# Optimization experiments

Hardware: AMD Instinct MI355X
Metric: run time of the kernel (lower is better)

The kernel has to match this reference:

```python
"""Two-layer hybrid streaming-encoder trunk (chunk-causal, CHUNK = 64 frames).

Layer 0 (even): RMSNorm -> ONE combined input projection whose columns are split
  between mixer A (gMLP chunked spatial gating, 4 head groups, 128-position blocks,
  block lower-triangular at 64-frame chunk granularity) and mixer B (multi-scale
  trailing mean pooling minus identity, 4 channel groups with windows 2/4/8/16)
  -> concat -> ONE output projection -> residual; RMSNorm -> SwiGLU FFN -> residual.
Layer 1 (odd): RMSNorm -> ONE combined input projection split between mixer C
  (Conformer conv module: GLU -> causal depthwise conv width 31 -> LayerNorm -> swish)
  and mixer D (short gated conv: B * conv3(C * x)) -> concat -> ONE output projection
  -> residual; RMSNorm -> SwiGLU FFN -> residual.
Final RMSNorm.

Input  x: (BATCH, SEQ, D_MODEL) float32.   Output: (BATCH, SEQ, D_MODEL).
"""
import jax, jax.numpy as jnp
from jax import lax

D_MODEL = 1024
BATCH = 4
SEQ = 8192
DEPTH = 2

CHUNK = 64
N_EVEN = (DEPTH + 1) // 2
N_ODD = DEPTH // 2

A_WIDTH = D_MODEL // 2
A_HEADS = 4
A_HEAD_DIM = A_WIDTH // A_HEADS
A_BLOCK = 128
B_WIDTH = D_MODEL // 2
POOL_WINDOWS = (2, 4, 8, 16)
B_GROUPS = len(POOL_WINDOWS)
B_GROUP_DIM = B_WIDTH // B_GROUPS
EVEN_IN = 2 * A_WIDTH + B_WIDTH
EVEN_MIX = A_WIDTH + B_WIDTH

C_WIDTH = D_MODEL // 2
C_KERNEL = 31
D_WIDTH = D_MODEL // 2
D_KERNEL = 3
ODD_IN = 2 * C_WIDTH + 3 * D_WIDTH
ODD_MIX = C_WIDTH + D_WIDTH

D_FF = -(-8 * D_MODEL // (3 * 256)) * 256
EPS = 1e-6


def rmsnorm(x, g):
    xf = x.astype(jnp.float32)
    y = xf * lax.rsqrt(jnp.mean(xf * xf, axis=-1, keepdims=True) + EPS)
    return (y * g.astype(jnp.float32)).astype(x.dtype)


def layernorm(x, g, b):
    xf = x.astype(jnp.float32)
    mu = jnp.mean(xf, axis=-1, keepdims=True)
    var = jnp.mean(jnp.square(xf - mu), axis=-1, keepdims=True)
    y = (xf - mu) * lax.rsqrt(var + EPS)
    return (y * g.astype(jnp.float32) + b.astype(jnp.float32)).astype(x.dtype)


def causal_depthwise_conv(x, w):
    k, c = w.shape
    return lax.conv_general_dilated(
        x, w[:, None, :].astype(x.dtype), window_strides=(1,), padding=[(k - 1, 0)],
        dimension_numbers=("NWC", "WIO", "NWC"), feature_group_count=c)


def mixer_a(u, v, w_s, b_s, ln_g, ln_b):
    bsz, s, _ = u.shape
    v = layernorm(v, ln_g, ln_b).reshape(bsz, s // A_BLOCK, A_BLOCK, A_HEADS, A_HEAD_DIM)
    pos = jnp.arange(A_BLOCK)
    mask = (pos[:, None] // CHUNK) >= (pos[None, :] // CHUNK)
    w = jnp.where(mask[None], w_s, jnp.zeros_like(w_s))
    sv = jnp.einsum("hij,bnjhd->bnihd", w, v) + b_s.T[None, None, :, :, None]
    return u * sv.reshape(bsz, s, A_WIDTH)


def mixer_b(x, w_pool, scale):
    bsz, s, _ = x.shape
    xf = x.astype(jnp.float32)
    csum = jnp.cumsum(xf, axis=1)
    t = jnp.arange(s)
    outs = []
    for gi, win in enumerate(POOL_WINDOWS):
        sl = slice(gi * B_GROUP_DIM, (gi + 1) * B_GROUP_DIM)
        cg = csum[..., sl]
        shifted = jnp.pad(cg, ((0, 0), (win, 0), (0, 0)))[:, :s]
        cnt = jnp.minimum(t + 1, win).astype(jnp.float32)[None, :, None]
        outs.append((cg - shifted) / cnt - xf[..., sl])
    pooled = jnp.stack(outs, axis=2).astype(x.dtype)
    y = jnp.einsum("bsgc,gcd->bsgd", pooled, w_pool).reshape(bsz, s, B_WIDTH)
    return y * scale


def mixer_c(a, g, w_dw, b_dw, ln_g, ln_b):
    h = a * jax.nn.sigmoid(g)
    h = causal_depthwise_conv(h, w_dw) + b_dw
    h = layernorm(h, ln_g, ln_b)
    return jax.nn.silu(h)


def mixer_d(bg, cg, xin, w_dw):
    return bg * causal_depthwise_conv(cg * xin, w_dw)


def swiglu(h, wg, wu, wd):
    return (jax.nn.silu(h @ wg) * (h @ wu)) @ wd


def setup_inputs(seed: int = 0) -> dict:
    key = jax.random.key(seed)
    ks = jax.random.split(key, 24)
    f = jnp.float32

    def nrm(k, shape, fan_in):
        return jax.random.normal(k, shape, f) * (fan_in ** -0.5)

    def gain(k, shape):
        return jnp.ones(shape, f) + 0.02 * jax.random.normal(k, shape, f)

    def small(k, shape):
        return 0.02 * jax.random.normal(k, shape, f)

    return {
        "x": jax.random.normal(ks[0], (BATCH, SEQ, D_MODEL), f),
        "even_w_in": nrm(ks[1], (N_EVEN, D_MODEL, EVEN_IN), D_MODEL),
        "even_w_out": nrm(ks[2], (N_EVEN, EVEN_MIX, D_MODEL), EVEN_MIX),
        "a_w_s": nrm(ks[3], (N_EVEN, A_HEADS, A_BLOCK, A_BLOCK), A_BLOCK),
        "a_b_s": gain(ks[4], (N_EVEN, A_HEADS, A_BLOCK)),
        "a_ln_g": gain(ks[5], (N_EVEN, A_WIDTH)),
        "a_ln_b": small(ks[6], (N_EVEN, A_WIDTH)),
        "b_w_pool": nrm(ks[7], (N_EVEN, B_GROUPS, B_GROUP_DIM, B_GROUP_DIM), B_GROUP_DIM),
        "b_scale": gain(ks[8], (N_EVEN, B_WIDTH)),
        "odd_w_in": nrm(ks[9], (N_ODD, D_MODEL, ODD_IN), D_MODEL),
        "odd_w_out": nrm(ks[10], (N_ODD, ODD_MIX, D_MODEL), ODD_MIX),
        "c_w_dw": nrm(ks[11], (N_ODD, C_KERNEL, C_WIDTH), C_KERNEL),
        "c_b_dw": small(ks[12], (N_ODD, C_WIDTH)),
        "c_ln_g": gain(ks[13], (N_ODD, C_WIDTH)),
        "c_ln_b": small(ks[14], (N_ODD, C_WIDTH)),
        "d_w_dw": nrm(ks[15], (N_ODD, D_KERNEL, D_WIDTH), D_KERNEL),
        "norm_mix_g": gain(ks[16], (DEPTH, D_MODEL)),
        "norm_ffn_g": gain(ks[17], (DEPTH, D_MODEL)),
        "ffn_w_gate": nrm(ks[18], (DEPTH, D_MODEL, D_FF), D_MODEL),
        "ffn_w_up": nrm(ks[19], (DEPTH, D_MODEL, D_FF), D_MODEL),
        "ffn_w_down": nrm(ks[20], (DEPTH, D_FF, D_MODEL), D_FF),
        "final_norm_g": gain(ks[21], (D_MODEL,)),
    }


def reference(x, even_w_in, even_w_out, a_w_s, a_b_s, a_ln_g, a_ln_b, b_w_pool, b_scale,
              odd_w_in, odd_w_out, c_w_dw, c_b_dw, c_ln_g, c_ln_b, d_w_dw,
              norm_mix_g, norm_ffn_g, ffn_w_gate, ffn_w_up, ffn_w_down, final_norm_g):
    h = x
    for layer in range(DEPTH):
        hn = rmsnorm(h, norm_mix_g[layer])
        if layer % 2 == 0:
            e = layer // 2
            z = hn @ even_w_in[e]
            za = jax.nn.gelu(z[..., :2 * A_WIDTH])
            u, v = za[..., :A_WIDTH], za[..., A_WIDTH:]
            zb = z[..., 2 * A_WIDTH:]
            ya = mixer_a(u, v, a_w_s[e], a_b_s[e], a_ln_g[e], a_ln_b[e])
            yb = mixer_b(zb, b_w_pool[e], b_scale[e])
            h = h + jnp.concatenate([ya, yb], axis=-1) @ even_w_out[e]
        else:
            o = layer // 2
            z = hn @ odd_w_in[o]
            ca = z[..., :C_WIDTH]
            cgt = z[..., C_WIDTH:2 * C_WIDTH]
            off = 2 * C_WIDTH
            dbg = z[..., off:off + D_WIDTH]
            dcg = z[..., off + D_WIDTH:off + 2 * D_WIDTH]
            dxin = z[..., off + 2 * D_WIDTH:]
            yc = mixer_c(ca, cgt, c_w_dw[o], c_b_dw[o], c_ln_g[o], c_ln_b[o])
            yd = mixer_d(dbg, dcg, dxin, d_w_dw[o])
            h = h + jnp.concatenate([yc, yd], axis=-1) @ odd_w_out[o]
        h = h + swiglu(rmsnorm(h, norm_ffn_g[layer]), ffn_w_gate[layer], ffn_w_up[layer],
                       ffn_w_down[layer])
    return rmsnorm(h, final_norm_g)
```

## Files before the change

### kernel.hip

```cpp
#include <hip/hip_runtime.h>
#include <hip/hip_cooperative_groups.h>
#include <cstdio>
#include <cstdint>
namespace cg = cooperative_groups;

#ifndef MK_PER_PHASE
#define MK_PER_PHASE 0
#endif

#ifndef PROBE_DUP
#define PROBE_DUP 0
#endif

#define LAS __attribute__((address_space(3)))
typedef unsigned short bf16_t;
typedef short bf16x8 __attribute__((ext_vector_type(8)));
typedef short s16x4 __attribute__((ext_vector_type(4)));
typedef float f32x4 __attribute__((ext_vector_type(4)));
typedef float f32x2 __attribute__((ext_vector_type(2)));
typedef unsigned u32x4 __attribute__((ext_vector_type(4)));
typedef unsigned u32x2 __attribute__((ext_vector_type(2)));

constexpr int M_TOK = 32768, D = 1024, SEQ = 8192;
constexpr int EVEN_IN = 1536, ODD_IN = 2560, DFF = 2816, GU = 2 * DFF;
constexpr float EPS = 1e-6f;
constexpr int NWAVES = 8, NTHREADS = 512;

constexpr size_t MiB = 1u << 20;
constexpr size_t WS_CTL = 0, CTL_BYTES = 1 * MiB;
constexpr size_t WS_WIN0 = 2 * MiB, WS_WOUT0 = 5 * MiB, WS_WGU0 = 7 * MiB, WS_WDN0 = 18 * MiB;
constexpr size_t WS_WIN1 = 24 * MiB, WS_WOUT1 = 29 * MiB, WS_WGU1 = 31 * MiB, WS_WDN1 = 42 * MiB;
constexpr size_t WS_WS = 48 * MiB, WS_WP = 49 * MiB;
constexpr size_t WS_SS = 50 * MiB;
constexpr size_t WS_XB = 64 * MiB;
constexpr size_t WS_Y = 128 * MiB;
constexpr size_t WS_Z = 192 * MiB;
constexpr size_t WS_END = 368 * MiB;

constexpr int LDS_BYTES = 147456;
constexpr int LDS_MISC_OFF = LDS_BYTES - 256;
constexpr int CW_BAR = 4096;
#ifndef USE_CG_SYNC
#define USE_CG_SYNC 0
#endif

__device__ __forceinline__ unsigned cvt_pk_bf16(float lo, float hi) { unsigned r; asm volatile("v_cvt_pk_bf16_f32 %0, %1, %2" : "=v"(r) : "v"(lo), "v"(hi)); return r; }
__device__ __forceinline__ float bf_lo(unsigned u) { return __uint_as_float(u << 16); }
__device__ __forceinline__ float bf_hi(unsigned u) { return __uint_as_float(u & 0xffff0000u); }
__device__ __forceinline__ float wave_sum(float v) {
#pragma unroll
    for (int o = 1; o < 64; o <<= 1) v += __shfl_xor(v, o);
    return v;
}
__device__ __forceinline__ float sigmoid_f(float x) { return __builtin_amdgcn_rcpf(1.0f + __expf(-x)); }
__device__ __forceinline__ float silu_f(float x) { return x * sigmoid_f(x); }
__device__ __forceinline__ float gelu_tanh_f(float x) { const float u = 0.7978845608028654f * (x + 0.044715f * x * x * x); return x * sigmoid_f(2.0f * u); }
__device__ __forceinline__ void unpack8(const u32x4 r, float (&v)[8]) {
    v[0] = bf_lo(r.x); v[1] = bf_hi(r.x); v[2] = bf_lo(r.y); v[3] = bf_hi(r.y); v[4] = bf_lo(r.z); v[5] = bf_hi(r.z); v[6] = bf_lo(r.w); v[7] = bf_hi(r.w);
}
__device__ __forceinline__ u32x4 pack8(const float (&v)[8]) {
    u32x4 r; r.x = cvt_pk_bf16(v[0], v[1]); r.y = cvt_pk_bf16(v[2], v[3]); r.z = cvt_pk_bf16(v[4], v[5]); r.w = cvt_pk_bf16(v[6], v[7]); return r;
}
__device__ __forceinline__ float row_rstd(const float* ss, int row) {
    const f32x4* p = (const f32x4*)(ss + (size_t)row * 16);
    const f32x4 a = p[0], b = p[1], c = p[2], d = p[3];
    const f32x4 s = (a + b) + (c + d);
    return rsqrtf(((s.x + s.y) + (s.z + s.w)) * (1.0f / 1024.0f) + EPS);
}


typedef __attribute__((address_space(1))) unsigned gu32;
#define XB_TMO      128
#define XB_XCNT(j)  (256  + 64 * (j))
#define XB_XSUB(j)  (1280 + 64 * (j))
#define XB_XGEN(j)  (2304 + 64 * (j))
#define XB_TOP      3328
#define XB_TOPGEN   3392
#define XCD_BAR_WORDS 3456
#define XB_SPIN_CAP (1u << 18)
__device__ __forceinline__ unsigned xb_ld(unsigned* p)              { return __hip_atomic_load(p, __ATOMIC_RELAXED, __HIP_MEMORY_SCOPE_AGENT); }
__device__ __forceinline__ unsigned xb_add(unsigned* p, unsigned v) { return __hip_atomic_fetch_add(p, v, __ATOMIC_RELAXED, __HIP_MEMORY_SCOPE_AGENT); }
__device__ __forceinline__ unsigned xb_xcc_id() { return (unsigned)__builtin_amdgcn_s_getreg((3 << 11) | 20) & 0xFu; }
#define XB_SPIN(cond, bar) do { unsigned _sp = 0; while (cond) { __builtin_amdgcn_s_sleep(1); \
    if ((++_sp & 255u) == 0u) { if (xb_ld(&(bar)[XB_TMO])) break; if (_sp > XB_SPIN_CAP) { atomicAdd(&(bar)[XB_TMO], 1u); break; } } } } while (0)
struct XcdBarrier { unsigned* bar; unsigned x; volatile LAS unsigned* st; };
__device__ __forceinline__ XcdBarrier xcd_barrier_post(unsigned* bar, volatile LAS unsigned* st) {
    XcdBarrier b; b.bar = bar; b.x = xb_xcc_id(); b.st = st;
    if (threadIdx.x == 0) (void)xb_add(&bar[XB_XCNT(b.x)], 1u);
    return b;
}
__device__ __forceinline__ void xcd_barrier_complete(unsigned* bar, unsigned x, unsigned& nloc, unsigned& nx) {
    const unsigned G = gridDim.x * gridDim.y * gridDim.z;
    unsigned sum, cnt, mine, sp = 0u;
    for (;;) {
        sum = 0u; cnt = 0u; mine = 0u;
#pragma unroll
        for (unsigned j = 0; j < 16; ++j) { const unsigned c = xb_ld(&bar[XB_XCNT(j)]); sum += c; cnt += (c > 0u) ? 1u : 0u; mine = (j == x) ? c : mine; }
        if (sum == G) break;
        __builtin_amdgcn_s_sleep(1);
        if ((++sp & 255u) == 0u) { if (xb_ld(&bar[XB_TMO])) break; if (sp > XB_SPIN_CAP) { atomicAdd(&bar[XB_TMO], 1u); break; } }
    }
    nloc = mine > 0u ? mine : 1u; nx = cnt > 0u ? cnt : 1u;
}
__device__ __forceinline__ void xcd_barrier(const XcdBarrier& b) {
    asm volatile("s_waitcnt vmcnt(0)" ::: "memory");
    __syncthreads();
    if (threadIdx.x == 0) {
        unsigned* bar = b.bar;
        __builtin_amdgcn_s_waitcnt(0);
        unsigned nloc = b.st[0], nx = b.st[1];
        if (nloc == 0u) { xcd_barrier_complete(bar, b.x, nloc, nx); b.st[0] = nloc; b.st[1] = nx; }
        const unsigned old = xb_add(&bar[XB_XSUB(b.x)], 1u);
        const unsigned gen = old / nloc;
        if (old + 1u == (gen + 1u) * nloc) {
            __builtin_amdgcn_fence(__ATOMIC_RELEASE, "agent");
            asm volatile("s_waitcnt vmcnt(0)" ::: "memory");
            const unsigned og = xb_add(&bar[XB_TOP], 1u);
            const unsigned tg = og / nx;
            if (og + 1u == (tg + 1u) * nx) xb_add(&bar[XB_TOPGEN], 1u);
            else XB_SPIN(xb_ld(&bar[XB_TOPGEN]) == tg, bar);
            __builtin_amdgcn_fence(__ATOMIC_ACQUIRE, "agent");
            xb_add(&bar[XB_XGEN(b.x)], 1u);
            asm volatile("s_waitcnt vmcnt(0)" ::: "memory");
        } else {
            XB_SPIN(xb_ld(&bar[XB_XGEN(b.x)]) == gen, bar);
            __builtin_amdgcn_fence(__ATOMIC_ACQUIRE, "agent");
            asm volatile("s_waitcnt vmcnt(0)" ::: "memory");
        }
    }
    __syncthreads();
}

__device__ __forceinline__ float row_sumsq_part(const float* ss, int row, int fq) { const f32x4 a = *(const f32x4*)(ss + (size_t)row * 16 + 4 * fq); return (a.x + a.y) + (a.z + a.w); }
__device__ __forceinline__ float rstd_from_part(float p) { p += __shfl_xor(p, 16); p += __shfl_xor(p, 32); return rsqrtf(p * (1.0f / 1024.0f) + EPS); }

namespace pg8 {
constexpr int BM = 256, BK = 64, HALF = 128, HTB = HALF * BK * 2, STAGE_BYTES = 8 * HTB, NXCD = 8, WGM = 8;
__device__ __forceinline__ int lds_byte(int r, int c) { const int st = (r >> 4) * 2 + (c >> 5), rr = r & 15, cc = c & 31, ob = rr * 64 + cc * 2; return st * 1024 + (ob ^ (((ob >> 9) & 1) << 5)); }
__device__ __forceinline__ void stage_rc(int b, int& R, int& C) { const int st = b / 1024, sb = b % 1024, swz = sb ^ (((sb >> 9) & 1) << 5); R = (st >> 1) * 16 + swz / 64; C = (st & 1) * 32 + (swz % 64) / 2; }
__device__ __forceinline__ int perm32(int rho) { const int n = rho >> 4, i = rho & 15; return 8 * (i >> 2) + 4 * n + (i & 3); }

struct Unit { int pm, pn; };
struct Gemm { const bf16_t* A; const bf16_t* Bt; int M, N, K; };

struct StaticOrder {
    int nM, nN, nwg, G, c;
    __device__ void init(int M, int N, int G_, int c_) { nM = M / BM; nN = N / BM; nwg = nM * nN; G = G_; c = c_; }
    __device__ bool next(int i, Unit& u) const {
        const long L = (long)i * G + c; if (L >= nwg) return false;
        int wgid = (int)L; { const int q = nwg / NXCD, r = nwg % NXCD, xcd = wgid % NXCD, off = wgid / NXCD; wgid = (xcd < r ? xcd * (q + 1) : r * (q + 1) + (xcd - r) * q) + off; }
        const int nig = WGM * nN, gid = wgid / nig, fm = gid * WGM, gsz = (nM - fm) < WGM ? (nM - fm) : WGM;
        u.pm = fm + ((wgid % nig) % gsz); u.pn = (wgid % nig) / gsz; return true;
    }
};

struct EpiScaleBf16 {
    static constexpr bool PERM = true;
    bf16_t* O; int ldc; const float* ss; int gelu_tiles;
    __device__ __forceinline__ void operator()(const f32x4 (&acc)[2][2][4][2], const Unit& u, int wr, int wc, int fr, int fq) const {
        const int row0 = u.pm * BM + wr * 64 + fr, col0 = u.pn * BM + wc * 32 + 8 * fq;
        const bool act = u.pn < gelu_tiles;
        float part[2][4];
#pragma unroll
        for (int ai = 0; ai < 2; ++ai)
#pragma unroll
            for (int m = 0; m < 4; ++m) part[ai][m] = row_sumsq_part(ss, row0 + ai * HALF + m * 16, fq);
#pragma unroll
        for (int ai = 0; ai < 2; ++ai)
#pragma unroll
            for (int m = 0; m < 4; ++m) {
                const int row = row0 + ai * HALF + m * 16; const float rs = rstd_from_part(part[ai][m]);
                bf16_t* rowp = O + (size_t)row * ldc + col0;
#pragma unroll
                for (int bj = 0; bj < 2; ++bj) {
                    f32x4 v0 = acc[ai][bj][m][0] * rs, v1 = acc[ai][bj][m][1] * rs;
                    if (act) {
#pragma unroll
                        for (int j = 0; j < 4; ++j) { v0[j] = gelu_tanh_f(v0[j]); v1[j] = gelu_tanh_f(v1[j]); }
                    }
                    u32x4 w; w.x = cvt_pk_bf16(v0[0], v0[1]); w.y = cvt_pk_bf16(v0[2], v0[3]); w.z = cvt_pk_bf16(v1[0], v1[1]); w.w = cvt_pk_bf16(v1[2], v1[3]);
                    *(u32x4*)(rowp + bj * HALF) = w;
                }
            }
    }
};
struct EpiSwiGLU {
    static constexpr bool PERM = true;
    bf16_t* O; const float* ss;
    __device__ __forceinline__ void operator()(const f32x4 (&acc)[2][2][4][2], const Unit& u, int wr, int wc, int fr, int fq) const {
        const int row0 = u.pm * BM + wr * 64 + fr, f0 = u.pn * HALF + wc * 32 + 8 * fq;
        float part[2][4];
#pragma unroll
        for (int ai = 0; ai < 2; ++ai)
#pragma unroll
            for (int m = 0; m < 4; ++m) part[ai][m] = row_sumsq_part(ss, row0 + ai * HALF + m * 16, fq);
#pragma unroll
        for (int ai = 0; ai < 2; ++ai)
#pragma unroll
            for (int m = 0; m < 4; ++m) {
                const int row = row0 + ai * HALF + m * 16; const float rs = rstd_from_part(part[ai][m]);
                const f32x4 g0 = acc[ai][0][m][0] * rs, g1 = acc[ai][0][m][1] * rs, u0 = acc[ai][1][m][0] * rs, u1 = acc[ai][1][m][1] * rs;
                f32x4 a0, a1;
#pragma unroll
                for (int j = 0; j < 4; ++j) { a0[j] = silu_f(g0[j]) * u0[j]; a1[j] = silu_f(g1[j]) * u1[j]; }
                u32x4 w; w.x = cvt_pk_bf16(a0[0], a0[1]); w.y = cvt_pk_bf16(a0[2], a0[3]); w.z = cvt_pk_bf16(a1[0], a1[1]); w.w = cvt_pk_bf16(a1[2], a1[3]);
                *(u32x4*)(O + (size_t)row * DFF + f0) = w;
            }
    }
};
struct EpiResid {
    static constexpr bool PERM = true;
    bf16_t* xb; float* ss;
    __device__ __forceinline__ void operator()(const f32x4 (&acc)[2][2][4][2], const Unit& u, int wr, int wc, int fr, int fq) const {
        const int row0 = u.pm * BM + wr * 64 + fr, col0 = u.pn * BM + wc * 32 + 8 * fq;
#pragma unroll
        for (int ai = 0; ai < 2; ++ai) {
            u32x4 rv[4][2];
#pragma unroll
            for (int m = 0; m < 4; ++m)
#pragma unroll
                for (int bj = 0; bj < 2; ++bj) rv[m][bj] = *(const u32x4*)(xb + (size_t)(row0 + ai * HALF + m * 16) * D + col0 + bj * HALF);
#pragma unroll
            for (int m = 0; m < 4; ++m) {
                const int row = row0 + ai * HALF + m * 16; float q = 0.f;
#pragma unroll
                for (int bj = 0; bj < 2; ++bj) {
                    float r[8]; unpack8(rv[m][bj], r);
                    const f32x4 a0 = acc[ai][bj][m][0], a1 = acc[ai][bj][m][1];
                    float h[8];
#pragma unroll
                    for (int j = 0; j < 4; ++j) { h[j] = r[j] + a0[j]; h[4 + j] = r[4 + j] + a1[j]; }
#pragma unroll
                    for (int j = 0; j < 8; ++j) q += h[j] * h[j];
                    *(u32x4*)(xb + (size_t)row * D + col0 + bj * HALF) = pack8(h);
                }
                q += __shfl_xor(q, 16); q += __shfl_xor(q, 32);
                if (fq == 0) ss[(size_t)row * 16 + u.pn * 4 + wc] = q;
            }
            asm volatile("" ::: "memory");
        }
    }
};

template <class Epi, bool ALIGN_EPI, bool SP2>
__device__ __forceinline__ void gemm_phase(LAS unsigned char* lds, const Gemm g, const StaticOrder& S, const Epi& E) {
    int tid_ = threadIdx.x; asm volatile("" : "+v"(tid_));
    const int tid = tid_, wid = __builtin_amdgcn_readfirstlane(tid >> 6), lane = tid & 63, wr = wid >> 2, wc = wid & 3, fr = lane & 15, fq = lane >> 4;
    const int K = g.K, nt = K / BK;
    unsigned voffA[2], voffB[2];
#pragma unroll
    for (int i = 0; i < 2; ++i) { int R, C; stage_rc(tid * 16 + i * 8192, R, C); const int Rb = Epi::PERM ? ((R & ~31) + perm32(R & 31)) : R;
        voffA[i] = (unsigned)(R * K + C) * 2u; voffB[i] = (unsigned)(Rb * K + C) * 2u; }
    const size_t kstep = (size_t)(BK * 2);
    const size_t hstep = (size_t)HALF * K * 2;
    const size_t tstep = 2 * hstep;
    const unsigned ldsw = (unsigned)wid * 1024u;
    const int aoff = lds_byte(wr * 64 + fr, fq * 8), boff = lds_byte(wc * 32 + fr, fq * 8);
#define PG8_SA(b, h) (((b) * 2 + (h)) * HTB)
#define PG8_SB(b, h) ((4 + (b) * 2 + (h)) * HTB)
#define PG8_STAGE(bufoff, gbase, voff) do { _Pragma("unroll") for (int _i = 0; _i < 2; ++_i) \
        __builtin_amdgcn_global_load_lds((const unsigned*)((const char*)(gbase) + (voff)[_i]), (LAS unsigned*)(lds + (bufoff) + ldsw + _i * 8192), 16, 0, 0); } while (0)
#define PG8_LDA(dst, b, h) do { _Pragma("unroll") for (int m = 0; m < 4; ++m) _Pragma("unroll") for (int k = 0; k < 2; ++k) dst[m][k] = *(const LAS bf16x8*)(lds + PG8_SA(b, h) + aoff + m * 2048 + k * 1024); } while (0)
#define PG8_LDB(dst, b, h) do { _Pragma("unroll") for (int n = 0; n < 2; ++n) _Pragma("unroll") for (int k = 0; k < 2; ++k) dst[n][k] = *(const LAS bf16x8*)(lds + PG8_SB(b, h) + boff + n * 2048 + k * 1024); } while (0)
#define PG8_MMA(ai, bj, At, Bt) do { __builtin_amdgcn_s_setprio(1); _Pragma("unroll") for (int m = 0; m < 4; ++m) _Pragma("unroll") for (int n = 0; n < 2; ++n) _Pragma("unroll") for (int k = 0; k < 2; ++k) \
        acc[ai][bj][m][n] = __builtin_amdgcn_mfma_f32_16x16x32_bf16(Bt[n][k], At[m][k], acc[ai][bj][m][n], 0, 0, 0); __builtin_amdgcn_s_setprio(0); } while (0)
#define PG8_WAIT_V(n) asm volatile("s_waitcnt vmcnt(" #n ")" ::: "memory")
#define PG8_WAIT_L(n) asm volatile("s_waitcnt lgkmcnt(" #n ")" ::: "memory")
#define PG8_BAR __builtin_amdgcn_s_barrier()
#define PG8_SCHED __builtin_amdgcn_sched_barrier(0)
    Unit cur, nxt; int ui = 0;
    if (!S.next(0, cur)) return;
    f32x4 acc[2][2][4][2];
#pragma unroll
    for (int a = 0; a < 2; ++a)
#pragma unroll
        for (int b = 0; b < 2; ++b)
#pragma unroll
            for (int m = 0; m < 4; ++m)
#pragma unroll
                for (int n = 0; n < 2; ++n) acc[a][b][m][n] = (f32x4){0.f, 0.f, 0.f, 0.f};
    bf16x8 At[4][2], B0[2][2], B1[2][2];
    const char* cA = (const char*)g.A + (size_t)cur.pm * tstep; const char* cB = (const char*)g.Bt + (size_t)cur.pn * tstep;
    if constexpr (SP2) {
        PG8_STAGE(PG8_SB(0, 0), cB, voffB); PG8_STAGE(PG8_SB(0, 1), cB + hstep, voffB); PG8_STAGE(PG8_SA(0, 0), cA, voffA); PG8_STAGE(PG8_SA(0, 1), cA + hstep, voffA);
        if (wr == 1) PG8_BAR;
        PG8_WAIT_V(2); PG8_BAR;
        PG8_STAGE(PG8_SB(1, 0), cB + kstep, voffB); PG8_STAGE(PG8_SA(1, 0), cA + kstep, voffA); PG8_STAGE(PG8_SB(1, 1), cB + hstep + kstep, voffB);
        PG8_WAIT_V(6); PG8_BAR;
    } else {
        PG8_STAGE(PG8_SB(0, 0), cB, voffB); PG8_STAGE(PG8_SA(0, 0), cA, voffA); PG8_STAGE(PG8_SB(0, 1), cB + hstep, voffB); PG8_STAGE(PG8_SA(0, 1), cA + hstep, voffA);
        if (wr == 1) PG8_BAR;
        PG8_WAIT_V(4); PG8_BAR;
        PG8_STAGE(PG8_SB(1, 0), cB + kstep, voffB); PG8_STAGE(PG8_SA(1, 0), cA + kstep, voffA); PG8_STAGE(PG8_SB(1, 1), cB + hstep + kstep, voffB);
        PG8_WAIT_V(6); PG8_BAR;
    }
    for (;;) {
        const bool has_next = S.next(ui + 1, nxt);
        const char* nA = has_next ? (const char*)g.A + (size_t)nxt.pm * tstep : cA; const char* nB = has_next ? (const char*)g.Bt + (size_t)nxt.pn * tstep : cB;
        for (int t = 0; t < nt; t += 2) {
            const bool last = (t == nt - 2);
            const char* a1 = cA + (size_t)(t + 1) * kstep;
            const char* a2 = last ? nA : cA + (size_t)(t + 2) * kstep; const char* b2 = last ? nB : cB + (size_t)(t + 2) * kstep;
            const char* a3 = a2 + kstep; const char* b3 = b2 + kstep;
            if constexpr (SP2) {
            PG8_LDB(B0, 0, 0); PG8_LDB(B1, 0, 1); PG8_SCHED; PG8_LDA(At, 0, 0); PG8_STAGE(PG8_SA(1, 1), a1 + hstep, voffA);
            PG8_WAIT_V(8); PG8_WAIT_L(0); PG8_BAR; PG8_MMA(0, 0, At, B0); PG8_MMA(0, 1, At, B1); PG8_BAR; PG8_SCHED;
            PG8_LDA(At, 0, 1); PG8_STAGE(PG8_SB(0, 0), b2, voffB); PG8_STAGE(PG8_SB(0, 1), b2 + hstep, voffB); PG8_STAGE(PG8_SA(0, 0), a2, voffA);
            PG8_WAIT_V(8); PG8_WAIT_L(0); PG8_BAR; PG8_MMA(1, 0, At, B0); PG8_MMA(1, 1, At, B1); PG8_BAR; PG8_SCHED;
            PG8_LDB(B0, 1, 0); PG8_LDB(B1, 1, 1); PG8_SCHED; PG8_LDA(At, 1, 0); PG8_STAGE(PG8_SA(0, 1), a2 + hstep, voffA);
            PG8_WAIT_V(8); PG8_WAIT_L(0); PG8_BAR; PG8_MMA(0, 0, At, B0); PG8_MMA(0, 1, At, B1); PG8_BAR; PG8_SCHED;
            PG8_LDA(At, 1, 1); PG8_STAGE(PG8_SB(1, 0), b3, voffB); PG8_STAGE(PG8_SB(1, 1), b3 + hstep, voffB); PG8_STAGE(PG8_SA(1, 0), a3, voffA);
            PG8_WAIT_V(8); PG8_WAIT_L(0); PG8_BAR; PG8_MMA(1, 0, At, B0); PG8_MMA(1, 1, At, B1); PG8_BAR; PG8_SCHED;
            } else {
            PG8_LDB(B0, 0, 0); PG8_SCHED; PG8_LDA(At, 0, 0); PG8_STAGE(PG8_SA(1, 1), a1 + hstep, voffA);
            PG8_WAIT_L(8); PG8_BAR; PG8_WAIT_L(0); PG8_MMA(0, 0, At, B0); PG8_BAR; PG8_SCHED;
            PG8_LDB(B1, 0, 1); PG8_STAGE(PG8_SB(0, 0), b2, voffB);
            PG8_BAR; PG8_WAIT_L(0); PG8_MMA(0, 1, At, B1); PG8_BAR;
            PG8_LDA(At, 0, 1); PG8_STAGE(PG8_SA(0, 0), a2, voffA);
            PG8_BAR; PG8_WAIT_L(0); PG8_MMA(1, 0, At, B0); PG8_BAR; PG8_SCHED;
            PG8_STAGE(PG8_SB(0, 1), b2 + hstep, voffB);
            PG8_WAIT_V(6); PG8_BAR; PG8_MMA(1, 1, At, B1); PG8_BAR;
            PG8_LDB(B0, 1, 0); PG8_SCHED; PG8_LDA(At, 1, 0); PG8_STAGE(PG8_SA(0, 1), a2 + hstep, voffA);
            PG8_WAIT_L(8); PG8_BAR; PG8_WAIT_L(0); PG8_MMA(0, 0, At, B0); PG8_BAR; PG8_SCHED;
            PG8_LDB(B1, 1, 1); PG8_STAGE(PG8_SB(1, 0), b3, voffB);
            PG8_BAR; PG8_WAIT_L(0); PG8_MMA(0, 1, At, B1); PG8_BAR;
            PG8_LDA(At, 1, 1); PG8_STAGE(PG8_SA(1, 0), a3, voffA);
            PG8_BAR; PG8_WAIT_L(0); PG8_MMA(1, 0, At, B0); PG8_BAR; PG8_SCHED;
            PG8_STAGE(PG8_SB(1, 1), b3 + hstep, voffB);
            PG8_WAIT_V(6); PG8_BAR; PG8_MMA(1, 1, At, B1); PG8_BAR;
            }
        }
        if constexpr (ALIGN_EPI) { if (wr == 0) PG8_BAR; }
        E(acc, cur, wr, wc, fr, fq);
        if (!has_next) break;
#pragma unroll
        for (int a = 0; a < 2; ++a)
#pragma unroll
            for (int b = 0; b < 2; ++b)
#pragma unroll
                for (int m = 0; m < 4; ++m)
#pragma unroll
                    for (int n = 0; n < 2; ++n) acc[a][b][m][n] = (f32x4){0.f, 0.f, 0.f, 0.f};
        cur = nxt; cA = nA; cB = nB; ++ui;
        if constexpr (ALIGN_EPI) { if (wr == 1) PG8_BAR; }
    }
    PG8_WAIT_V(0);
    if constexpr (!ALIGN_EPI) { if (wr == 0) PG8_BAR; }
    PG8_BAR;
#undef PG8_SA
#undef PG8_SB
#undef PG8_STAGE
#undef PG8_LDA
#undef PG8_LDB
#undef PG8_MMA
#undef PG8_WAIT_V
#undef PG8_WAIT_L
#undef PG8_BAR
#undef PG8_SCHED
}
}

struct Args {
    const float* x; const float* even_w_in; const float* even_w_out; const float* a_w_s; const float* a_b_s; const float* a_ln_g; const float* a_ln_b;
    const float* b_w_pool; const float* b_scale; const float* odd_w_in; const float* odd_w_out; const float* c_w_dw; const float* c_b_dw; const float* c_ln_g; const float* c_ln_b;
    const float* d_w_dw; const float* norm_mix_g; const float* norm_ffn_g; const float* ffn_w_gate; const float* ffn_w_up; const float* ffn_w_down; const float* final_norm_g;
    float* out; unsigned char* ws; int ph_lo, ph_hi;
};

__device__ __forceinline__ void p0_transpose_item(const float* W, int K, int N, bf16_t* WT, int grp, int gstride, int goff, const float* gk, LAS float* scr, int item, int lane) {
    const int nblk = N / 32, kb = item / nblk, nb = item % nblk, k0 = 64 * kb, n0 = 32 * nb;
#pragma unroll 8
    for (int i = 0; i < 32; ++i) { const int kk = 2 * i + (lane >> 5); float v = W[(size_t)(k0 + kk) * N + n0 + (lane & 31)]; if (gk) v *= gk[k0 + kk]; scr[kk * 33 + (lane & 31)] = v; }
    asm volatile("s_waitcnt lgkmcnt(0)" ::: "memory");
    const int c = lane & 7;
    const int drow0 = (n0 / grp) * gstride + goff + (n0 % grp);
#pragma unroll
    for (int j = 0; j < 4; ++j) { const int n = (lane >> 3) + 8 * j; const LAS float* s = scr + (8 * c) * 33 + n;
        u32x4 o; o.x = cvt_pk_bf16(s[0 * 33], s[1 * 33]); o.y = cvt_pk_bf16(s[2 * 33], s[3 * 33]); o.z = cvt_pk_bf16(s[4 * 33], s[5 * 33]); o.w = cvt_pk_bf16(s[6 * 33], s[7 * 33]);
        *(u32x4*)(WT + (size_t)(drow0 + n) * K + k0 + 8 * c) = o; }
    asm volatile("s_waitcnt lgkmcnt(0)" ::: "memory");
}

__device__ __forceinline__ void p0_prologue(const Args& A, LAS unsigned char* lds, int vcu, int G) {
    int tid_ = threadIdx.x; asm volatile("" : "+v"(tid_));
    const int tid = tid_, lane = tid & 63, wave = __builtin_amdgcn_readfirstlane(tid >> 6);
    LAS float* scr = (LAS float*)(lds + wave * 16384);
    const int gw = vcu * NWAVES + wave, NGW = G * NWAVES;
    unsigned char* ws = A.ws;
    constexpr int I_IN0 = 16 * (EVEN_IN / 32), I_OUT = 16 * (D / 32), I_FF = 16 * (DFF / 32), I_DN = (DFF / 64) * (D / 32), I_IN1 = 16 * (ODD_IN / 32), I_WP = 2 * 4;
    constexpr int PER_LAYER_FFN = 2 * I_FF + I_DN;
    constexpr int NITEMS = I_IN0 + I_OUT + I_IN1 + I_OUT + 2 * PER_LAYER_FFN + 4 * I_WP;
    for (int it = gw; it < NITEMS; it += NGW) {
        int r = it;
        if (r < I_IN0) { p0_transpose_item(A.even_w_in, D, EVEN_IN, (bf16_t*)(ws + WS_WIN0), EVEN_IN, 0, 0, A.norm_mix_g, scr, r, lane); continue; } r -= I_IN0;
        if (r < I_OUT) { p0_transpose_item(A.even_w_out, D, D, (bf16_t*)(ws + WS_WOUT0), D, 0, 0, nullptr, scr, r, lane); continue; } r -= I_OUT;
        if (r < I_IN1) { p0_transpose_item(A.odd_w_in, D, ODD_IN, (bf16_t*)(ws + WS_WIN1), ODD_IN, 0, 0, A.norm_mix_g + D, scr, r, lane); continue; } r -= I_IN1;
        if (r < I_OUT) { p0_transpose_item(A.odd_w_out, D, D, (bf16_t*)(ws + WS_WOUT1), D, 0, 0, nullptr, scr, r, lane); continue; } r -= I_OUT;
        if (r < 2 * PER_LAYER_FFN) {
            const int layer = r / PER_LAYER_FFN; r -= layer * PER_LAYER_FFN;
            bf16_t* wgu = (bf16_t*)(ws + (layer ? WS_WGU1 : WS_WGU0)); bf16_t* wdn = (bf16_t*)(ws + (layer ? WS_WDN1 : WS_WDN0));
            const float* gk = A.norm_ffn_g + layer * D;
            if (r < I_FF) { p0_transpose_item(A.ffn_w_gate + (size_t)layer * D * DFF, D, DFF, wgu, 128, 256, 0, gk, scr, r, lane); continue; } r -= I_FF;
            if (r < I_FF) { p0_transpose_item(A.ffn_w_up + (size_t)layer * D * DFF, D, DFF, wgu, 128, 256, 128, gk, scr, r, lane); continue; } r -= I_FF;
            p0_transpose_item(A.ffn_w_down + (size_t)layer * DFF * D, DFF, D, wdn, D, 0, 0, nullptr, scr, r, lane); continue;
        }
        r -= 2 * PER_LAYER_FFN;
        { const int g = r / I_WP; r -= g * I_WP;
          p0_transpose_item(A.b_w_pool + (size_t)g * 128 * 128, 128, 128, (bf16_t*)(ws + WS_WP) + (size_t)g * 128 * 128, 128, 0, 0, nullptr, scr, r, lane); }
    }
    { bf16_t* wm = (bf16_t*)(ws + WS_WS);
      for (int e = (vcu * NTHREADS + tid) * 2; e < 4 * 128 * 128; e += G * NTHREADS * 2) {
          const int i = (e >> 7) & 127, j = e & 127; const bool keep = (i >> 6) >= (j >> 6);
          const float a = keep ? A.a_w_s[e] : 0.f, b = keep ? A.a_w_s[e + 1] : 0.f;
          *(unsigned*)(wm + e) = cvt_pk_bf16(a, b); } }
    { bf16_t* xb = (bf16_t*)(ws + WS_XB); float* ss = (float*)(ws + WS_SS);
      for (int m = gw; m < M_TOK; m += NGW) {
          const f32x4* xr = (const f32x4*)(A.x + (size_t)m * D) + lane; f32x4 v[4]; float s = 0.f;
#pragma unroll
          for (int j = 0; j < 4; ++j) { v[j] = xr[64 * j]; s += (v[j].x * v[j].x + v[j].y * v[j].y) + (v[j].z * v[j].z + v[j].w * v[j].w); }
          s = wave_sum(s);
          u32x2* o8 = (u32x2*)(xb + (size_t)m * D) + lane;
#pragma unroll
          for (int j = 0; j < 4; ++j) { u32x2 w; w.x = cvt_pk_bf16(v[j].x, v[j].y); w.y = cvt_pk_bf16(v[j].z, v[j].w); o8[64 * j] = w; }
          if (lane < 4) { f32x4 t = (f32x4){0.f, 0.f, 0.f, 0.f}; if (lane == 0) t.x = s; *((f32x4*)(ss + (size_t)m * 16) + lane) = t; }
      } }
}

constexpr int VN_STRIDE = 1056;
__device__ __forceinline__ void mixer_even(const Args& A, LAS unsigned char* lds, int vcu, int G) {
    int tid_ = threadIdx.x; asm volatile("" : "+v"(tid_));
    const int tid = tid_, lane = tid & 63, w = __builtin_amdgcn_readfirstlane(tid >> 6), fr = lane & 15, fq = lane >> 4;
    const bf16_t* Z = (const bf16_t*)(A.ws + WS_Z); bf16_t* Y = (bf16_t*)(A.ws + WS_Y);
    const bf16_t* Wm = (const bf16_t*)(A.ws + WS_WS); const bf16_t* WpT = (const bf16_t*)(A.ws + WS_WP);
    for (int blk = vcu; blk < M_TOK / 128; blk += G) {
        const int row_base = blk * 128;
        {
            float lg[8], lb[8];
            { const f32x4 g0 = *(const f32x4*)(A.a_ln_g + 8 * lane), g1 = *(const f32x4*)(A.a_ln_g + 8 * lane + 4), b0 = *(const f32x4*)(A.a_ln_b + 8 * lane), b1 = *(const f32x4*)(A.a_ln_b + 8 * lane + 4);
#pragma unroll
              for (int j = 0; j < 4; ++j) { lg[j] = g0[j]; lg[4 + j] = g1[j]; lb[j] = b0[j]; lb[4 + j] = b1[j]; } }
#pragma unroll 4
            for (int tt = 0; tt < 16; ++tt) {
                const int tok = 16 * w + tt; const size_t row = (size_t)(row_base + tok);
                const u32x4 raw = *(const u32x4*)(Z + row * EVEN_IN + 512 + 8 * lane);
                float v[8]; unpack8(raw, v);
                float s = ((v[0] + v[1]) + (v[2] + v[3])) + ((v[4] + v[5]) + (v[6] + v[7]));
                const float mu = wave_sum(s) * (1.0f / 512.0f);
                float q = 0.f;
#pragma unroll
                for (int j = 0; j < 8; ++j) { v[j] -= mu; q += v[j] * v[j]; }
                const float rstd = rsqrtf(wave_sum(q) * (1.0f / 512.0f) + EPS);
#pragma unroll
                for (int j = 0; j < 8; ++j) v[j] = v[j] * rstd * lg[j] + lb[j];
                *(LAS u32x4*)(lds + tok * VN_STRIDE + lane * 16) = pack8(v);
            }
        }
        __syncthreads();
        {
            const int h = w >> 1, dh = w & 1;
            const int q4 = (lane >> 2) & 3, p4 = lane & 3;
            const LAS unsigned char* vbase = lds + (4 * fq + q4) * VN_STRIDE + (h * 128 + dh * 64 + 4 * p4) * 2;
#pragma unroll
            for (int mh = 0; mh < 2; ++mh) {
                f32x4 acc[4][4];
#pragma unroll
                for (int m = 0; m < 4; ++m)
#pragma unroll
                    for (int n = 0; n < 4; ++n) acc[m][n] = (f32x4){0.f, 0.f, 0.f, 0.f};
#pragma unroll
                for (int ks = 0; ks < 4; ++ks) {
                    if (mh == 0 && ks >= 2) continue;
                    bf16x8 vf[4];
#pragma unroll
                    for (int n = 0; n < 4; ++n) {
                        const s16x4 lo = __builtin_amdgcn_ds_read_tr16_b64_v4i16((LAS s16x4*)(vbase + (ks * 32) * VN_STRIDE + n * 32));
                        const s16x4 hi = __builtin_amdgcn_ds_read_tr16_b64_v4i16((LAS s16x4*)(vbase + (ks * 32 + 16) * VN_STRIDE + n * 32));
                        vf[n] = (bf16x8){lo.x, lo.y, lo.z, lo.w, hi.x, hi.y, hi.z, hi.w};
                    }
#pragma unroll
                    for (int m = 0; m < 4; ++m) {
                        const bf16_t* wp = Wm + ((size_t)(h * 128 + (4 * mh + m) * 16 + fr) * 128 + ks * 32 + 4 * fq);
                        const u32x2 wlo = *(const u32x2*)wp, whi = *(const u32x2*)(wp + 16);
                        union { u32x4 u; bf16x8 b; } wf; wf.u = (u32x4){wlo.x, wlo.y, whi.x, whi.y};
#pragma unroll
                        for (int n = 0; n < 4; ++n) acc[m][n] = __builtin_amdgcn_mfma_f32_16x16x32_bf16(vf[n], wf.b, acc[m][n], 0, 0, 0);
                    }
                }
#pragma unroll
                for (int m = 0; m < 4; ++m) {
                    const int i = (4 * mh + m) * 16 + fr; const float bs = A.a_b_s[h * 128 + i]; const size_t row = (size_t)(row_base + i);
#pragma unroll
                    for (int n = 0; n < 4; ++n) {
                        const int d = h * 128 + dh * 64 + n * 16 + 4 * fq;
                        const u32x2 ur = *(const u32x2*)(Z + row * EVEN_IN + d);
                        const f32x4 sv = acc[m][n];
                        u32x2 o; o.x = cvt_pk_bf16(bf_lo(ur.x) * (sv.x + bs), bf_hi(ur.x) * (sv.y + bs)); o.y = cvt_pk_bf16(bf_lo(ur.y) * (sv.z + bs), bf_hi(ur.y) * (sv.w + bs));
                        *(u32x2*)(Y + row * D + d) = o;
                    }
                }
            }
        }
        {
            const int tok = 16 * w + fr; const int row = row_base + tok; const int pos = row & (SEQ - 1);
#pragma unroll 1
            for (int g = 0; g < 4; ++g) {
                const int win = 2 << g;
                const int cnt = (pos + 1 < win) ? pos + 1 : win; const float inv = 1.0f / (float)cnt;
                f32x4 acc[8];
#pragma unroll
                for (int n = 0; n < 8; ++n) acc[n] = (f32x4){0.f, 0.f, 0.f, 0.f};
#pragma unroll 1
                for (int ks = 0; ks < 4; ++ks) {
                    const int c0 = g * 128 + ks * 32 + 8 * fq;
                    const bf16_t* zp = Z + (size_t)row * EVEN_IN + 1024 + c0;
                    float x0[8]; unpack8(*(const u32x4*)zp, x0);
                    float s[8];
#pragma unroll
                    for (int j = 0; j < 8; ++j) s[j] = x0[j];
                    for (int k = 1; k < cnt; ++k) { float xv[8]; unpack8(*(const u32x4*)(zp - (size_t)k * EVEN_IN), xv);
#pragma unroll
                        for (int j = 0; j < 8; ++j) s[j] += xv[j]; }
#pragma unroll
                    for (int j = 0; j < 8; ++j) s[j] = s[j] * inv - x0[j];
                    union { u32x4 u; bf16x8 b; } pf; pf.u = pack8(s);
#pragma unroll
                    for (int n = 0; n < 8; ++n) {
                        const bf16x8 wf = *(const bf16x8*)(WpT + ((size_t)(g * 128 + n * 16 + fr) * 128 + ks * 32 + 8 * fq));
                        acc[n] = __builtin_amdgcn_mfma_f32_16x16x32_bf16(wf, pf.b, acc[n], 0, 0, 0);
                    }
                }
#pragma unroll
                for (int n = 0; n < 8; ++n) {
                    const int d = g * 128 + n * 16 + 4 * fq;
                    const f32x4 sc = *(const f32x4*)(A.b_scale + d);
                    u32x2 o; o.x = cvt_pk_bf16(acc[n].x * sc.x, acc[n].y * sc.y); o.y = cvt_pk_bf16(acc[n].z * sc.z, acc[n].w * sc.w);
                    *(u32x2*)(Y + (size_t)row * D + 512 + d) = o;
                }
            }
        }
        __syncthreads();
    }
}

template <int S, int T> __device__ __forceinline__ void conv_t(f32x2 (&acc)[32], const f32x2 (&wt)[31], const f32x2 hv) {
    if constexpr (T < 32) { if constexpr (S - T >= 0 && S - T <= 30) acc[T] = acc[T] + wt[S - T] * hv; conv_t<S, T + 1>(acc, wt, hv); }
}
template <int S> __device__ __forceinline__ void conv_s(f32x2 (&acc)[32], const f32x2 (&wt)[31], const LAS unsigned char* hp) {
    if constexpr (S < 62) {
        const unsigned hr = *(const LAS unsigned*)(hp + S * 1024);
        conv_t<S, 0>(acc, wt, (f32x2){bf_lo(hr), bf_hi(hr)});
        conv_s<S + 1>(acc, wt, hp);
    }
}
__device__ __forceinline__ void mixer_odd(const Args& A, LAS unsigned char* lds, int vcu, int G) {
    int tid_ = threadIdx.x; asm volatile("" : "+v"(tid_));
    const int tid = tid_, lane = tid & 63, w = __builtin_amdgcn_readfirstlane(tid >> 6);
    const bf16_t* Z = (const bf16_t*)(A.ws + WS_Z); bf16_t* Y = (bf16_t*)(A.ws + WS_Y);
    constexpr int TT = 64, HALO = 30, HROWS = TT + HALO;
    for (int tile = vcu; tile < M_TOK / TT; tile += G) {
        const int t0 = tile * TT; const int pos0 = t0 & (SEQ - 1);
        for (int task = tid; task < HROWS * 64; task += NTHREADS) {
            const int r = task >> 6, c8 = task & 63; const int pos = pos0 + r - HALO;
            u32x4 o = (u32x4){0u, 0u, 0u, 0u};
            if (pos >= 0) {
                const bf16_t* zp = Z + (size_t)(t0 + r - HALO) * ODD_IN + 8 * c8;
                float a[8], g[8]; unpack8(*(const u32x4*)zp, a); unpack8(*(const u32x4*)(zp + 512), g);
#pragma unroll
                for (int j = 0; j < 8; ++j) a[j] = a[j] * sigmoid_f(g[j]);
                o = pack8(a);
            }
            *(LAS u32x4*)(lds + r * 1024 + c8 * 16) = o;
        }
        __syncthreads();
        const int cp = tid & 255, th = tid >> 8;
        f32x2 acc[32];
        {
            f32x2 wt[31];
            const float* wbase = A.c_w_dw + 2 * cp;
#pragma unroll
            for (int j = 0; j < 31; ++j) wt[j] = *(const f32x2*)(wbase + j * 512);
            const f32x2 bias = *(const f32x2*)(A.c_b_dw + 2 * cp);
#pragma unroll
            for (int t = 0; t < 32; ++t) acc[t] = bias;
            const LAS unsigned char* hp = lds + (32 * th) * 1024 + 4 * cp;
            conv_s<0>(acc, wt, hp);
        }
        __syncthreads();
#pragma unroll
        for (int t = 0; t < 32; ++t) *(LAS unsigned*)(lds + (32 * th + t) * 1024 + 4 * cp) = cvt_pk_bf16(acc[t].x, acc[t].y);
        __syncthreads();
        {
            float lg[8], lb[8];
            { const f32x4 g0 = *(const f32x4*)(A.c_ln_g + 8 * lane), g1 = *(const f32x4*)(A.c_ln_g + 8 * lane + 4), b0 = *(const f32x4*)(A.c_ln_b + 8 * lane), b1 = *(const f32x4*)(A.c_ln_b + 8 * lane + 4);
#pragma unroll
              for (int j = 0; j < 4; ++j) { lg[j] = g0[j]; lg[4 + j] = g1[j]; lb[j] = b0[j]; lb[4 + j] = b1[j]; } }
#pragma unroll 2
            for (int tt = 0; tt < 8; ++tt) {
                const int tok = 8 * w + tt;
                float v[8]; unpack8(*(const LAS u32x4*)(lds + tok * 1024 + lane * 16), v);
                float s = ((v[0] + v[1]) + (v[2] + v[3])) + ((v[4] + v[5]) + (v[6] + v[7]));
                const float mu = wave_sum(s) * (1.0f / 512.0f);
                float q = 0.f;
#pragma unroll
                for (int j = 0; j < 8; ++j) { v[j] -= mu; q += v[j] * v[j]; }
                const float rstd = rsqrtf(wave_sum(q) * (1.0f / 512.0f) + EPS);
#pragma unroll
                for (int j = 0; j < 8; ++j) v[j] = silu_f(v[j] * rstd * lg[j] + lb[j]);
                *(u32x4*)(Y + (size_t)(t0 + tok) * D + 8 * lane) = pack8(v);
            }
        }
        {
            const int c8 = tid & 63, tsub = tid >> 6;
            float w0[8], w1[8], w2[8];
            { const float* wp = A.d_w_dw + 8 * c8;
              const f32x4 a0 = *(const f32x4*)wp, a1 = *(const f32x4*)(wp + 4), b0 = *(const f32x4*)(wp + 512), b1 = *(const f32x4*)(wp + 516), c0 = *(const f32x4*)(wp + 1024), c1 = *(const f32x4*)(wp + 1028);
#pragma unroll
              for (int j = 0; j < 4; ++j) { w0[j] = a0[j]; w0[4 + j] = a1[j]; w1[j] = b0[j]; w1[4 + j] = b1[j]; w2[j] = c0[j]; w2[4 + j] = c1[j]; } }
#pragma unroll 2
            for (int it = 0; it < 8; ++it) {
                const int tok = it * 8 + tsub; const int row = t0 + tok; const int pos = pos0 + tok;
                const bf16_t* zp = Z + (size_t)row * ODD_IN + 1024 + 8 * c8;
                float bg[8], c[8], xi[8], p[8], o[8];
                unpack8(*(const u32x4*)zp, bg);
                unpack8(*(const u32x4*)(zp + 512), c); unpack8(*(const u32x4*)(zp + 1024), xi);
#pragma unroll
                for (int j = 0; j < 8; ++j) o[j] = w2[j] * (c[j] * xi[j]);
                if (pos >= 1) { unpack8(*(const u32x4*)(zp - ODD_IN + 512), c); unpack8(*(const u32x4*)(zp - ODD_IN + 1024), xi);
#pragma unroll
                    for (int j = 0; j < 8; ++j) o[j] += w1[j] * (c[j] * xi[j]); }
                if (pos >= 2) { unpack8(*(const u32x4*)(zp - 2 * ODD_IN + 512), c); unpack8(*(const u32x4*)(zp - 2 * ODD_IN + 1024), xi);
#pragma unroll
                    for (int j = 0; j < 8; ++j) o[j] += w0[j] * (c[j] * xi[j]); }
#pragma unroll
                for (int j = 0; j < 8; ++j) p[j] = bg[j] * o[j];
                *(u32x4*)(Y + (size_t)row * D + 512 + 8 * c8) = pack8(p);
            }
        }
        __syncthreads();
    }
}

__device__ __forceinline__ void final_norm(const Args& A, int vcu, int G) {
    int tid_ = threadIdx.x; asm volatile("" : "+v"(tid_));
    const int tid = tid_, lane = tid & 63, wave = __builtin_amdgcn_readfirstlane(tid >> 6);
    const int gw = vcu * NWAVES + wave, NGW = G * NWAVES;
    const float* ss = (const float*)(A.ws + WS_SS); const bf16_t* xb = (const bf16_t*)(A.ws + WS_XB);
    f32x4 gg[4];
#pragma unroll
    for (int j = 0; j < 4; ++j) gg[j] = *((const f32x4*)A.final_norm_g + 2 * lane + 128 * (j >> 1) + (j & 1));
    for (int m = gw; m < M_TOK; m += NGW) {
        const float rs = row_rstd(ss, m);
        const u32x4* xr = (const u32x4*)(xb + (size_t)m * D) + lane;
        f32x4* orow = (f32x4*)(A.out + (size_t)m * D);
#pragma unroll
        for (int hh = 0; hh < 2; ++hh) {
            float v[8]; unpack8(xr[64 * hh], v);
            orow[128 * hh + 2 * lane] = (f32x4){v[0], v[1], v[2], v[3]} * rs * gg[2 * hh];
            orow[128 * hh + 2 * lane + 1] = (f32x4){v[4], v[5], v[6], v[7]} * rs * gg[2 * hh + 1];
        }
    }
}

#ifndef PG8_SP2
#define PG8_SP2 true
#endif
#ifndef PG8_ALIGN
#define PG8_ALIGN true
#endif
__global__ void __launch_bounds__(NTHREADS, 2) trunk_fwd(Args args) {
    extern __shared__ __attribute__((aligned(16))) unsigned char lds_raw[];
    LAS unsigned char* lds = (LAS unsigned char*)lds_raw;
    const int G = gridDim.x, bx = blockIdx.x;
    const int vcu = (G % 8 == 0) ? (bx % 8) * (G / 8) + bx / 8 : bx;
    const int lo = args.ph_lo, hi = args.ph_hi;
    unsigned char* ws = args.ws;
    bf16_t* XB = (bf16_t*)(ws + WS_XB); bf16_t* Yb = (bf16_t*)(ws + WS_Y); bf16_t* Zb = (bf16_t*)(ws + WS_Z); float* SS = (float*)(ws + WS_SS);
#ifndef KIND_MASK
#define KIND_MASK 0xff
#endif
#define KIND(b) (((KIND_MASK) >> (b)) & 1)
#define IN(k) (lo <= (k) && (k) < hi)
#if USE_CG_SYNC
#define SEAM(k) do { if (IN(k) && IN((k) + 1)) { cg::this_grid().sync(); } } while (0)
#else
    if (threadIdx.x < 2) ((volatile LAS unsigned*)(lds + LDS_MISC_OFF))[threadIdx.x] = 0u;
    __syncthreads();
    XcdBarrier bar = xcd_barrier_post((unsigned*)(ws + WS_CTL) + CW_BAR, (volatile LAS unsigned*)(lds + LDS_MISC_OFF));
    if (args.ph_lo < 0) cg::this_grid().sync();
#define SEAM(k) do { if (IN(k) && IN((k) + 1)) { xcd_barrier(bar); } } while (0)
#endif

    if (KIND(0) && IN(0)) { p0_prologue(args, lds, vcu, G); }
    SEAM(0);
#pragma unroll 1
    for (int layer = 0; layer < 2; ++layer) {
        const int pb = 1 + 5 * layer;
        if (KIND(1) && IN(pb + 0)) {
            const int N = layer ? ODD_IN : EVEN_IN;
            pg8::Gemm g{XB, (const bf16_t*)(ws + (layer ? WS_WIN1 : WS_WIN0)), M_TOK, N, D}; pg8::StaticOrder S; S.init(M_TOK, N, G, bx);
            pg8::EpiScaleBf16 E{Zb, N, SS, layer ? 0 : 4};
            pg8::gemm_phase<pg8::EpiScaleBf16, PG8_ALIGN, PG8_SP2>(lds, g, S, E);
        }
        SEAM(pb + 0);
        if (IN(pb + 1)) { if (layer == 0) { if (KIND(2)) mixer_even(args, lds, vcu, G); } else { if (KIND(3)) mixer_odd(args, lds, vcu, G); } }
        SEAM(pb + 1);
        if (KIND(4) && IN(pb + 2)) {
            pg8::Gemm g{Yb, (const bf16_t*)(ws + (layer ? WS_WOUT1 : WS_WOUT0)), M_TOK, D, D}; pg8::StaticOrder S; S.init(M_TOK, D, G, bx);
            pg8::EpiResid E{XB, SS};
            pg8::gemm_phase<pg8::EpiResid, PG8_ALIGN, PG8_SP2>(lds, g, S, E);
        }
        SEAM(pb + 2);
        if (KIND(5) && IN(pb + 3)) {
            pg8::Gemm g{XB, (const bf16_t*)(ws + (layer ? WS_WGU1 : WS_WGU0)), M_TOK, GU, D}; pg8::StaticOrder S; S.init(M_TOK, GU, G, bx);
            pg8::EpiSwiGLU E{Zb, SS};
            pg8::gemm_phase<pg8::EpiSwiGLU, PG8_ALIGN, PG8_SP2>(lds, g, S, E);
        }
        SEAM(pb + 3);
        if (KIND(6) && IN(pb + 4)) {
            pg8::Gemm g{Zb, (const bf16_t*)(ws + (layer ? WS_WDN1 : WS_WDN0)), M_TOK, D, DFF}; pg8::StaticOrder S; S.init(M_TOK, D, G, bx);
            pg8::EpiResid E{XB, SS};
            pg8::gemm_phase<pg8::EpiResid, PG8_ALIGN, PG8_SP2>(lds, g, S, E);
        }
        SEAM(pb + 4);
    }
    if (KIND(7) && IN(11)) final_norm(args, vcu, G);
#undef IN
#undef SEAM
}

extern "C" void kernel_launch(void* const* d_in, const int* in_sizes, int n_in, void* d_out, int out_size, void* d_ws, size_t ws_size, hipStream_t stream) {
    static int grid = 0;
    if (grid == 0) {
        if (n_in != 22 || in_sizes[0] != M_TOK * D || out_size != M_TOK * D || ws_size < WS_END) {
            fprintf(stderr, "kernel_launch: unexpected shapes: n_in %d in0 %d out %d ws %zu (need %zu)\n", n_in, n_in > 0 ? in_sizes[0] : -1, out_size, ws_size, (size_t)WS_END); grid = -1; return; }
        int dev = 0, cus = 0, per_cu = 0;
        if (hipGetDevice(&dev) != hipSuccess || hipDeviceGetAttribute(&cus, hipDeviceAttributeMultiprocessorCount, dev) != hipSuccess) { fprintf(stderr, "kernel_launch: device query failed\n"); grid = -1; return; }
        if (hipFuncSetAttribute((const void*)trunk_fwd, hipFuncAttributeMaxDynamicSharedMemorySize, LDS_BYTES) != hipSuccess) { fprintf(stderr, "kernel_launch: hipFuncSetAttribute failed\n"); grid = -1; return; }
        if (hipOccupancyMaxActiveBlocksPerMultiprocessor(&per_cu, (const void*)trunk_fwd, NTHREADS, LDS_BYTES) != hipSuccess || per_cu < 1) { fprintf(stderr, "kernel_launch: occupancy query says %d blocks/CU\n", per_cu); per_cu = 1; }
        (void)hipGetLastError();
        grid = cus;
        fprintf(stderr, "kernel_launch: cus %d per_cu %d grid %d\n", cus, per_cu, grid);
    }
    if (grid < 0) return;
    Args a{};
    const float** f = (const float**)&a;
    for (int i = 0; i < 22; ++i) f[i] = (const float*)d_in[i];
    a.out = (float*)d_out; a.ws = (unsigned char*)d_ws;
#if MK_PER_PHASE
    for (int p = 0; p < 12; ++p) {
        a.ph_lo = p; a.ph_hi = p + 1;
        for (int rep = 0; rep < 1 + ((PROBE_DUP >> p) & 1); ++rep)
            hipLaunchKernelGGL(trunk_fwd, dim3(grid), dim3(NTHREADS), LDS_BYTES, stream, a);
    }
#else
    a.ph_lo = 0; a.ph_hi = 12;
    if (hipMemsetAsync((char*)d_ws + WS_CTL, 0, 65536, stream) != hipSuccess) { fprintf(stderr, "kernel_launch: memset failed\n"); return; }
    void* kargs[] = {&a};
    hipError_t e = hipLaunchCooperativeKernel((const void*)trunk_fwd, dim3(grid), dim3(NTHREADS), kargs, LDS_BYTES, stream);
    if (e != hipSuccess) fprintf(stderr, "kernel_launch: cooperative launch failed: %s (grid %d)\n", hipGetErrorString(e), grid);
#endif
}
```

Before: 1.742 ms.

## Restructure mixer phases, prologue transposes and final norm for wider memory access

The prologue weight transpose now loads 64x64 tiles with vector f32x4 reads and applies the norm gain at pack time. The input and final-norm row loops process four rows per wave so more loads are in flight at once. In mixer_even, the pooling mixer is replaced by a sliding-window running sum per 16-token segment followed by a small MFMA projection with preloaded weights. The LayerNorm is changed to a single-pass 16-lane segmented reduction, and gating weights and u values are prefetched before the MFMA loop. The odd mixer moves the short-conv branch before the barrier, reuses loaded neighbours across four tokens, and also uses the segmented single-pass LayerNorm. The single-pass variance (mean of squares minus squared mean) can be slightly less accurate, and the larger register arrays may raise register pressure.

```diff
diff --git a/kernel.hip b/kernel.hip
--- a/kernel.hip
+++ b/kernel.hip
@@ -45,6 +45,7 @@
 #endif
 
 __device__ __forceinline__ unsigned cvt_pk_bf16(float lo, float hi) { unsigned r; asm volatile("v_cvt_pk_bf16_f32 %0, %1, %2" : "=v"(r) : "v"(lo), "v"(hi)); return r; }
+#define OPAQUE_S(p) asm volatile("" : "+s"(p))
 __device__ __forceinline__ float bf_lo(unsigned u) { return __uint_as_float(u << 16); }
 __device__ __forceinline__ float bf_hi(unsigned u) { return __uint_as_float(u & 0xffff0000u); }
 __device__ __forceinline__ float wave_sum(float v) {
@@ -367,27 +368,41 @@
     float* out; unsigned char* ws; int ph_lo, ph_hi;
 };
 
+constexpr int P0_SCR_BYTES = 64 * 65 * 4;
 __device__ __forceinline__ void p0_transpose_item(const float* W, int K, int N, bf16_t* WT, int grp, int gstride, int goff, const float* gk, LAS float* scr, int item, int lane) {
-    const int nblk = N / 32, kb = item / nblk, nb = item % nblk, k0 = 64 * kb, n0 = 32 * nb;
-#pragma unroll 8
-    for (int i = 0; i < 32; ++i) { const int kk = 2 * i + (lane >> 5); float v = W[(size_t)(k0 + kk) * N + n0 + (lane & 31)]; if (gk) v *= gk[k0 + kk]; scr[kk * 33 + (lane & 31)] = v; }
+    const int nblk = N / 64, kb = item / nblk, nb = item % nblk, k0 = 64 * kb, n0 = 64 * nb;
+    const int lr = lane >> 4, lc = 4 * (lane & 15);
+    f32x4 v[16];
+#pragma unroll
+    for (int i = 0; i < 16; ++i) v[i] = *(const f32x4*)(W + (size_t)(k0 + 4 * i + lr) * N + n0 + lc);
+#pragma unroll
+    for (int i = 0; i < 16; ++i) { LAS float* p = scr + (4 * i + lr) * 65 + lc; p[0] = v[i].x; p[1] = v[i].y; p[2] = v[i].z; p[3] = v[i].w; }
     asm volatile("s_waitcnt lgkmcnt(0)" ::: "memory");
     const int c = lane & 7;
+    float gv[8];
+    if (gk) { const f32x4 g0 = *(const f32x4*)(gk + k0 + 8 * c), g1 = *(const f32x4*)(gk + k0 + 8 * c + 4);
+#pragma unroll
+        for (int j = 0; j < 4; ++j) { gv[j] = g0[j]; gv[4 + j] = g1[j]; } }
+    else {
+#pragma unroll
+        for (int j = 0; j < 8; ++j) gv[j] = 1.0f; }
     const int drow0 = (n0 / grp) * gstride + goff + (n0 % grp);
 #pragma unroll
-    for (int j = 0; j < 4; ++j) { const int n = (lane >> 3) + 8 * j; const LAS float* s = scr + (8 * c) * 33 + n;
-        u32x4 o; o.x = cvt_pk_bf16(s[0 * 33], s[1 * 33]); o.y = cvt_pk_bf16(s[2 * 33], s[3 * 33]); o.z = cvt_pk_bf16(s[4 * 33], s[5 * 33]); o.w = cvt_pk_bf16(s[6 * 33], s[7 * 33]);
-        *(u32x4*)(WT + (size_t)(drow0 + n) * K + k0 + 8 * c) = o; }
+    for (int j = 0; j < 8; ++j) { const int n = (lane >> 3) + 8 * j; const LAS float* s = scr + (8 * c) * 65 + n;
+        float o[8];
+#pragma unroll
+        for (int e = 0; e < 8; ++e) o[e] = s[e * 65] * gv[e];
+        *(u32x4*)(WT + (size_t)(drow0 + n) * K + k0 + 8 * c) = pack8(o); }
     asm volatile("s_waitcnt lgkmcnt(0)" ::: "memory");
 }
 
 __device__ __forceinline__ void p0_prologue(const Args& A, LAS unsigned char* lds, int vcu, int G) {
     int tid_ = threadIdx.x; asm volatile("" : "+v"(tid_));
     const int tid = tid_, lane = tid & 63, wave = __builtin_amdgcn_readfirstlane(tid >> 6);
-    LAS float* scr = (LAS float*)(lds + wave * 16384);
+    LAS float* scr = (LAS float*)(lds + wave * P0_SCR_BYTES);
     const int gw = vcu * NWAVES + wave, NGW = G * NWAVES;
     unsigned char* ws = A.ws;
-    constexpr int I_IN0 = 16 * (EVEN_IN / 32), I_OUT = 16 * (D / 32), I_FF = 16 * (DFF / 32), I_DN = (DFF / 64) * (D / 32), I_IN1 = 16 * (ODD_IN / 32), I_WP = 2 * 4;
+    constexpr int I_IN0 = 16 * (EVEN_IN / 64), I_OUT = 16 * (D / 64), I_FF = 16 * (DFF / 64), I_DN = (DFF / 64) * (D / 64), I_IN1 = 16 * (ODD_IN / 64), I_WP = 2 * 2;
     constexpr int PER_LAYER_FFN = 2 * I_FF + I_DN;
     constexpr int NITEMS = I_IN0 + I_OUT + I_IN1 + I_OUT + 2 * PER_LAYER_FFN + 4 * I_WP;
     for (int it = gw; it < NITEMS; it += NGW) {
@@ -414,54 +429,163 @@
           const float a = keep ? A.a_w_s[e] : 0.f, b = keep ? A.a_w_s[e + 1] : 0.f;
           *(unsigned*)(wm + e) = cvt_pk_bf16(a, b); } }
     { bf16_t* xb = (bf16_t*)(ws + WS_XB); float* ss = (float*)(ws + WS_SS);
-      for (int m = gw; m < M_TOK; m += NGW) {
-          const f32x4* xr = (const f32x4*)(A.x + (size_t)m * D) + lane; f32x4 v[4]; float s = 0.f;
-#pragma unroll
-          for (int j = 0; j < 4; ++j) { v[j] = xr[64 * j]; s += (v[j].x * v[j].x + v[j].y * v[j].y) + (v[j].z * v[j].z + v[j].w * v[j].w); }
-          s = wave_sum(s);
-          u32x2* o8 = (u32x2*)(xb + (size_t)m * D) + lane;
-#pragma unroll
-          for (int j = 0; j < 4; ++j) { u32x2 w; w.x = cvt_pk_bf16(v[j].x, v[j].y); w.y = cvt_pk_bf16(v[j].z, v[j].w); o8[64 * j] = w; }
-          if (lane < 4) { f32x4 t = (f32x4){0.f, 0.f, 0.f, 0.f}; if (lane == 0) t.x = s; *((f32x4*)(ss + (size_t)m * 16) + lane) = t; }
+      for (int m0 = gw * 4; m0 < M_TOK; m0 += NGW * 4) {
+          f32x4 v[4][4];
+#pragma unroll
+          for (int r = 0; r < 4; ++r)
+#pragma unroll
+              for (int j = 0; j < 4; ++j) v[r][j] = *((const f32x4*)(A.x + (size_t)(m0 + r) * D) + lane + 64 * j);
+#pragma unroll
+          for (int r = 0; r < 4; ++r) {
+              float s = 0.f;
+#pragma unroll
+              for (int j = 0; j < 4; ++j) s += (v[r][j].x * v[r][j].x + v[r][j].y * v[r][j].y) + (v[r][j].z * v[r][j].z + v[r][j].w * v[r][j].w);
+              s = wave_sum(s);
+              u32x2* o8 = (u32x2*)(xb + (size_t)(m0 + r) * D) + lane;
+#pragma unroll
+              for (int j = 0; j < 4; ++j) { u32x2 w; w.x = cvt_pk_bf16(v[r][j].x, v[r][j].y); w.y = cvt_pk_bf16(v[r][j].z, v[r][j].w); o8[64 * j] = w; }
+              if (lane < 4) { f32x4 t = (f32x4){0.f, 0.f, 0.f, 0.f}; if (lane == 0) t.x = s; *((f32x4*)(ss + (size_t)(m0 + r) * 16) + lane) = t; }
+          }
       } }
 }
 
 constexpr int VN_STRIDE = 1056;
+constexpr int PL_STRIDE = 1040;
+__device__ __forceinline__ float seg16_sum(float v) { v += __shfl_xor(v, 1); v += __shfl_xor(v, 2); v += __shfl_xor(v, 4); v += __shfl_xor(v, 8); return v; }
+
+template <int NCH> struct PoolVec;
+template <> struct PoolVec<8> { typedef u32x4 T; static __device__ __forceinline__ T zero() { return (u32x4){0u, 0u, 0u, 0u}; }
+    static __device__ __forceinline__ void unpack(const T r, float (&v)[8]) { unpack8(r, v); }
+    static __device__ __forceinline__ T pack(const float (&v)[8]) { return pack8(v); } };
+template <> struct PoolVec<4> { typedef u32x2 T; static __device__ __forceinline__ T zero() { return (u32x2){0u, 0u}; }
+    static __device__ __forceinline__ void unpack(const T r, float (&v)[4]) { v[0] = bf_lo(r.x); v[1] = bf_hi(r.x); v[2] = bf_lo(r.y); v[3] = bf_hi(r.y); }
+    static __device__ __forceinline__ T pack(const float (&v)[4]) { T o; o.x = cvt_pk_bf16(v[0], v[1]); o.y = cvt_pk_bf16(v[2], v[3]); return o; } };
+template <int WIN, int NCH> __device__ __forceinline__ void pool_segment(const bf16_t* zp  , int posb, LAS unsigned char* dst  ) {
+    typedef PoolVec<NCH> PV; typedef typename PV::T VT;
+    constexpr int NR = 16 + WIN - 1;
+    VT raw[NR];
+#pragma unroll
+    for (int i = 0; i < NR; ++i) { const int rel = i - (WIN - 1); raw[i] = (posb + rel >= 0) ? *(const VT*)(zp + (long)rel * EVEN_IN) : PV::zero(); }
+    float s[NCH];
+#pragma unroll
+    for (int j = 0; j < NCH; ++j) s[j] = 0.f;
+#pragma unroll
+    for (int i = 0; i < WIN - 1; ++i) { float x[NCH]; PV::unpack(raw[i], x);
+#pragma unroll
+        for (int j = 0; j < NCH; ++j) s[j] += x[j]; }
+#pragma unroll
+    for (int i = 0; i < 16; ++i) {
+        float x[NCH]; PV::unpack(raw[i + WIN - 1], x);
+        const int pos = posb + i; const int cnt = (pos + 1 < WIN) ? pos + 1 : WIN; const float inv = 1.0f / (float)cnt;
+        float o[NCH];
+#pragma unroll
+        for (int j = 0; j < NCH; ++j) { s[j] += x[j]; o[j] = s[j] * inv - x[j]; }
+        *(LAS VT*)(dst + i * PL_STRIDE) = PV::pack(o);
+        float y[NCH]; PV::unpack(raw[i], y);
+#pragma unroll
+        for (int j = 0; j < NCH; ++j) s[j] -= y[j];
+    }
+}
+
 __device__ __forceinline__ void mixer_even(const Args& A, LAS unsigned char* lds, int vcu, int G) {
     int tid_ = threadIdx.x; asm volatile("" : "+v"(tid_));
     const int tid = tid_, lane = tid & 63, w = __builtin_amdgcn_readfirstlane(tid >> 6), fr = lane & 15, fq = lane >> 4;
     const bf16_t* Z = (const bf16_t*)(A.ws + WS_Z); bf16_t* Y = (bf16_t*)(A.ws + WS_Y);
     const bf16_t* Wm = (const bf16_t*)(A.ws + WS_WS); const bf16_t* WpT = (const bf16_t*)(A.ws + WS_WP);
+    const int hg = w >> 1, dh = w & 1;
     for (int blk = vcu; blk < M_TOK / 128; blk += G) {
-        const int row_base = blk * 128;
+        const int row_base = blk * 128; const int pos_base = row_base & (SEQ - 1);
         {
-            float lg[8], lb[8];
-            { const f32x4 g0 = *(const f32x4*)(A.a_ln_g + 8 * lane), g1 = *(const f32x4*)(A.a_ln_g + 8 * lane + 4), b0 = *(const f32x4*)(A.a_ln_b + 8 * lane), b1 = *(const f32x4*)(A.a_ln_b + 8 * lane + 4);
-#pragma unroll
-              for (int j = 0; j < 4; ++j) { lg[j] = g0[j]; lg[4 + j] = g1[j]; lb[j] = b0[j]; lb[4 + j] = b1[j]; } }
-#pragma unroll 4
-            for (int tt = 0; tt < 16; ++tt) {
-                const int tok = 16 * w + tt; const size_t row = (size_t)(row_base + tok);
-                const u32x4 raw = *(const u32x4*)(Z + row * EVEN_IN + 512 + 8 * lane);
-                float v[8]; unpack8(raw, v);
-                float s = ((v[0] + v[1]) + (v[2] + v[3])) + ((v[4] + v[5]) + (v[6] + v[7]));
-                const float mu = wave_sum(s) * (1.0f / 512.0f);
-                float q = 0.f;
-#pragma unroll
-                for (int j = 0; j < 8; ++j) { v[j] -= mu; q += v[j] * v[j]; }
-                const float rstd = rsqrtf(wave_sum(q) * (1.0f / 512.0f) + EPS);
-#pragma unroll
-                for (int j = 0; j < 8; ++j) v[j] = v[j] * rstd * lg[j] + lb[j];
-                *(LAS u32x4*)(lds + tok * VN_STRIDE + lane * 16) = pack8(v);
-            }
-        }
+            const int c = hg * 128 + 8 * fr, sg = dh * 4 + fq, ts = 16 * sg;
+            const bf16_t* zp = Z + (size_t)(row_base + ts) * EVEN_IN + 1024 + c;
+            LAS unsigned char* dst = lds + ts * PL_STRIDE + c * 2;
+            if (hg == 0) pool_segment<2, 8>(zp, pos_base + ts, dst);
+            else if (hg == 1) pool_segment<4, 8>(zp, pos_base + ts, dst);
+            else if (hg == 2) pool_segment<8, 8>(zp, pos_base + ts, dst);
+            else { pool_segment<16, 4>(zp, pos_base + ts, dst); pool_segment<16, 4>(zp + 4, pos_base + ts, dst + 8); }
+        }
+        bf16x8 wpf[4][4];
+        { const bf16_t* WpT_ = WpT; OPAQUE_S(WpT_);
+#pragma unroll
+        for (int n = 0; n < 4; ++n)
+#pragma unroll
+            for (int ks = 0; ks < 4; ++ks) wpf[n][ks] = *(const bf16x8*)(WpT_ + ((size_t)(hg * 128 + dh * 64 + n * 16 + fr) * 128 + ks * 32 + 8 * fq)); }
         __syncthreads();
         {
-            const int h = w >> 1, dh = w & 1;
+            f32x4 sc[4]; const float* bsc = A.b_scale; OPAQUE_S(bsc);
+#pragma unroll
+            for (int n = 0; n < 4; ++n) sc[n] = *(const f32x4*)(bsc + hg * 128 + dh * 64 + n * 16 + 4 * fq);
+#pragma unroll 2
+            for (int m = 0; m < 8; ++m) {
+                f32x4 acc[4];
+#pragma unroll
+                for (int n = 0; n < 4; ++n) acc[n] = (f32x4){0.f, 0.f, 0.f, 0.f};
+#pragma unroll
+                for (int ks = 0; ks < 4; ++ks) {
+                    const bf16x8 pf = *(const LAS bf16x8*)(lds + (m * 16 + fr) * PL_STRIDE + (hg * 128 + ks * 32 + 8 * fq) * 2);
+#pragma unroll
+                    for (int n = 0; n < 4; ++n) acc[n] = __builtin_amdgcn_mfma_f32_16x16x32_bf16(wpf[n][ks], pf, acc[n], 0, 0, 0);
+                }
+                const size_t row = (size_t)(row_base + m * 16 + fr);
+#pragma unroll
+                for (int n = 0; n < 4; ++n) {
+                    u32x2 o; o.x = cvt_pk_bf16(acc[n].x * sc[n].x, acc[n].y * sc[n].y); o.y = cvt_pk_bf16(acc[n].z * sc[n].z, acc[n].w * sc[n].w);
+                    *(u32x2*)(Y + row * D + 512 + hg * 128 + dh * 64 + n * 16 + 4 * fq) = o;
+                }
+            }
+        }
+        __syncthreads();
+        {
+            u32x4 raw[4][4];
+#pragma unroll
+            for (int r = 0; r < 4; ++r)
+#pragma unroll
+                for (int j = 0; j < 4; ++j) raw[r][j] = *(const u32x4*)(Z + (size_t)(row_base + 16 * w + 4 * r + fq) * EVEN_IN + 512 + 128 * j + 8 * fr);
+            float mu[4], rstd[4];
+#pragma unroll
+            for (int r = 0; r < 4; ++r) {
+                float s = 0.f, q = 0.f;
+#pragma unroll
+                for (int j = 0; j < 4; ++j) { float v[8]; unpack8(raw[r][j], v);
+#pragma unroll
+                    for (int e = 0; e < 8; ++e) { s += v[e]; q += v[e] * v[e]; } }
+                s = seg16_sum(s); q = seg16_sum(q);
+                mu[r] = s * (1.0f / 512.0f); const float var = fmaxf(q * (1.0f / 512.0f) - mu[r] * mu[r], 0.f); rstd[r] = rsqrtf(var + EPS);
+            }
+            const float* lgp = A.a_ln_g; const float* lbp = A.a_ln_b; OPAQUE_S(lgp); OPAQUE_S(lbp);
+#pragma unroll
+            for (int j = 0; j < 4; ++j) {
+                const f32x4 g0 = *(const f32x4*)(lgp + 128 * j + 8 * fr), g1 = *(const f32x4*)(lgp + 128 * j + 8 * fr + 4), b0 = *(const f32x4*)(lbp + 128 * j + 8 * fr), b1 = *(const f32x4*)(lbp + 128 * j + 8 * fr + 4);
+#pragma unroll
+                for (int r = 0; r < 4; ++r) {
+                    float v[8], o[8]; unpack8(raw[r][j], v);
+#pragma unroll
+                    for (int e = 0; e < 4; ++e) { o[e] = (v[e] - mu[r]) * rstd[r] * g0[e] + b0[e]; o[4 + e] = (v[4 + e] - mu[r]) * rstd[r] * g1[e] + b1[e]; }
+                    *(LAS u32x4*)(lds + (16 * w + 4 * r + fq) * VN_STRIDE + (128 * j + 8 * fr) * 2) = pack8(o);
+                }
+            }
+        }
+        __syncthreads();
+        {
+            const int h = hg;
             const int q4 = (lane >> 2) & 3, p4 = lane & 3;
             const LAS unsigned char* vbase = lds + (4 * fq + q4) * VN_STRIDE + (h * 128 + dh * 64 + 4 * p4) * 2;
 #pragma unroll
             for (int mh = 0; mh < 2; ++mh) {
+                u32x2 wlo[4][4], whi[4][4]; const bf16_t* Wm_ = Wm; OPAQUE_S(Wm_);
+#pragma unroll
+                for (int m = 0; m < 4; ++m)
+#pragma unroll
+                    for (int ks = 0; ks < 4; ++ks) {
+                        if (mh == 0 && ks >= 2) continue;
+                        const bf16_t* wp = Wm_ + ((size_t)(h * 128 + (4 * mh + m) * 16 + fr) * 128 + ks * 32 + 4 * fq);
+                        wlo[m][ks] = *(const u32x2*)wp; whi[m][ks] = *(const u32x2*)(wp + 16);
+                    }
+                u32x2 ur[4][4]; const float* abs_ = A.a_b_s; OPAQUE_S(abs_);
+#pragma unroll
+                for (int m = 0; m < 4; ++m)
+#pragma unroll
+                    for (int n = 0; n < 4; ++n) ur[m][n] = *(const u32x2*)(Z + (size_t)(row_base + (4 * mh + m) * 16 + fr) * EVEN_IN + h * 128 + dh * 64 + n * 16 + 4 * fq);
                 f32x4 acc[4][4];
 #pragma unroll
                 for (int m = 0; m < 4; ++m)
@@ -479,62 +603,21 @@
                     }
 #pragma unroll
                     for (int m = 0; m < 4; ++m) {
-                        const bf16_t* wp = Wm + ((size_t)(h * 128 + (4 * mh + m) * 16 + fr) * 128 + ks * 32 + 4 * fq);
-                        const u32x2 wlo = *(const u32x2*)wp, whi = *(const u32x2*)(wp + 16);
-                        union { u32x4 u; bf16x8 b; } wf; wf.u = (u32x4){wlo.x, wlo.y, whi.x, whi.y};
+                        union { u32x4 u; bf16x8 b; } wf; wf.u = (u32x4){wlo[m][ks].x, wlo[m][ks].y, whi[m][ks].x, whi[m][ks].y};
 #pragma unroll
                         for (int n = 0; n < 4; ++n) acc[m][n] = __builtin_amdgcn_mfma_f32_16x16x32_bf16(vf[n], wf.b, acc[m][n], 0, 0, 0);
                     }
                 }
 #pragma unroll
                 for (int m = 0; m < 4; ++m) {
-                    const int i = (4 * mh + m) * 16 + fr; const float bs = A.a_b_s[h * 128 + i]; const size_t row = (size_t)(row_base + i);
+                    const int i = (4 * mh + m) * 16 + fr; const float bs = abs_[h * 128 + i]; const size_t row = (size_t)(row_base + i);
 #pragma unroll
                     for (int n = 0; n < 4; ++n) {
                         const int d = h * 128 + dh * 64 + n * 16 + 4 * fq;
-                        const u32x2 ur = *(const u32x2*)(Z + row * EVEN_IN + d);
                         const f32x4 sv = acc[m][n];
-                        u32x2 o; o.x = cvt_pk_bf16(bf_lo(ur.x) * (sv.x + bs), bf_hi(ur.x) * (sv.y + bs)); o.y = cvt_pk_bf16(bf_lo(ur.y) * (sv.z + bs), bf_hi(ur.y) * (sv.w + bs));
+                        u32x2 o; o.x = cvt_pk_bf16(bf_lo(ur[m][n].x) * (sv.x + bs), bf_hi(ur[m][n].x) * (sv.y + bs)); o.y = cvt_pk_bf16(bf_lo(ur[m][n].y) * (sv.z + bs), bf_hi(ur[m][n].y) * (sv.w + bs));
                         *(u32x2*)(Y + row * D + d) = o;
                     }
-                }
-            }
-        }
-        {
-            const int tok = 16 * w + fr; const int row = row_base + tok; const int pos = row & (SEQ - 1);
-#pragma unroll 1
-            for (int g = 0; g < 4; ++g) {
-                const int win = 2 << g;
-                const int cnt = (pos + 1 < win) ? pos + 1 : win; const float inv = 1.0f / (float)cnt;
-                f32x4 acc[8];
-#pragma unroll
-                for (int n = 0; n < 8; ++n) acc[n] = (f32x4){0.f, 0.f, 0.f, 0.f};
-#pragma unroll 1
-                for (int ks = 0; ks < 4; ++ks) {
-                    const int c0 = g * 128 + ks * 32 + 8 * fq;
-                    const bf16_t* zp = Z + (size_t)row * EVEN_IN + 1024 + c0;
-                    float x0[8]; unpack8(*(const u32x4*)zp, x0);
-                    float s[8];
-#pragma unroll
-                    for (int j = 0; j < 8; ++j) s[j] = x0[j];
-                    for (int k = 1; k < cnt; ++k) { float xv[8]; unpack8(*(const u32x4*)(zp - (size_t)k * EVEN_IN), xv);
-#pragma unroll
-                        for (int j = 0; j < 8; ++j) s[j] += xv[j]; }
-#pragma unroll
-                    for (int j = 0; j < 8; ++j) s[j] = s[j] * inv - x0[j];
-                    union { u32x4 u; bf16x8 b; } pf; pf.u = pack8(s);
-#pragma unroll
-                    for (int n = 0; n < 8; ++n) {
-                        const bf16x8 wf = *(const bf16x8*)(WpT + ((size_t)(g * 128 + n * 16 + fr) * 128 + ks * 32 + 8 * fq));
-                        acc[n] = __builtin_amdgcn_mfma_f32_16x16x32_bf16(wf, pf.b, acc[n], 0, 0, 0);
-                    }
-                }
-#pragma unroll
-                for (int n = 0; n < 8; ++n) {
-                    const int d = g * 128 + n * 16 + 4 * fq;
-                    const f32x4 sc = *(const f32x4*)(A.b_scale + d);
-                    u32x2 o; o.x = cvt_pk_bf16(acc[n].x * sc.x, acc[n].y * sc.y); o.y = cvt_pk_bf16(acc[n].z * sc.z, acc[n].w * sc.w);
-                    *(u32x2*)(Y + (size_t)row * D + 512 + d) = o;
                 }
             }
         }
@@ -554,32 +637,39 @@
 }
 __device__ __forceinline__ void mixer_odd(const Args& A, LAS unsigned char* lds, int vcu, int G) {
     int tid_ = threadIdx.x; asm volatile("" : "+v"(tid_));
-    const int tid = tid_, lane = tid & 63, w = __builtin_amdgcn_readfirstlane(tid >> 6);
+    const int tid = tid_, lane = tid & 63, w = __builtin_amdgcn_readfirstlane(tid >> 6), fr = lane & 15, fq = lane >> 4;
     const bf16_t* Z = (const bf16_t*)(A.ws + WS_Z); bf16_t* Y = (bf16_t*)(A.ws + WS_Y);
     constexpr int TT = 64, HALO = 30, HROWS = TT + HALO;
     for (int tile = vcu; tile < M_TOK / TT; tile += G) {
         const int t0 = tile * TT; const int pos0 = t0 & (SEQ - 1);
-        for (int task = tid; task < HROWS * 64; task += NTHREADS) {
-            const int r = task >> 6, c8 = task & 63; const int pos = pos0 + r - HALO;
-            u32x4 o = (u32x4){0u, 0u, 0u, 0u};
-            if (pos >= 0) {
-                const bf16_t* zp = Z + (size_t)(t0 + r - HALO) * ODD_IN + 8 * c8;
-                float a[8], g[8]; unpack8(*(const u32x4*)zp, a); unpack8(*(const u32x4*)(zp + 512), g);
+#pragma unroll 1
+        for (int b = 0; b < 3; ++b) {
+            u32x4 ra[4], rg[4];
+#pragma unroll
+            for (int k = 0; k < 4; ++k) {
+                const int task = tid + (4 * b + k) * NTHREADS; const int r = task >> 6, c8 = task & 63; const int pos = pos0 + r - HALO;
+                ra[k] = (u32x4){0u, 0u, 0u, 0u}; rg[k] = (u32x4){0u, 0u, 0u, 0u};
+                if (r < HROWS && pos >= 0) { const bf16_t* zp = Z + (size_t)(t0 + r - HALO) * ODD_IN + 8 * c8; ra[k] = *(const u32x4*)zp; rg[k] = *(const u32x4*)(zp + 512); }
+            }
+#pragma unroll
+            for (int k = 0; k < 4; ++k) {
+                const int task = tid + (4 * b + k) * NTHREADS; const int r = task >> 6, c8 = task & 63;
+                float a[8], g[8]; unpack8(ra[k], a); unpack8(rg[k], g);
 #pragma unroll
                 for (int j = 0; j < 8; ++j) a[j] = a[j] * sigmoid_f(g[j]);
-                o = pack8(a);
-            }
-            *(LAS u32x4*)(lds + r * 1024 + c8 * 16) = o;
+                if (r < HROWS) *(LAS u32x4*)(lds + r * 1024 + c8 * 16) = pack8(a);
+            }
         }
         __syncthreads();
         const int cp = tid & 255, th = tid >> 8;
         f32x2 acc[32];
         {
             f32x2 wt[31];
-            const float* wbase = A.c_w_dw + 2 * cp;
+            const float* cw = A.c_w_dw; OPAQUE_S(cw); const float* cb = A.c_b_dw; OPAQUE_S(cb);
+            const float* wbase = cw + 2 * cp;
 #pragma unroll
             for (int j = 0; j < 31; ++j) wt[j] = *(const f32x2*)(wbase + j * 512);
-            const f32x2 bias = *(const f32x2*)(A.c_b_dw + 2 * cp);
+            const f32x2 bias = *(const f32x2*)(cb + 2 * cp);
 #pragma unroll
             for (int t = 0; t < 32; ++t) acc[t] = bias;
             const LAS unsigned char* hp = lds + (32 * th) * 1024 + 4 * cp;
@@ -588,52 +678,60 @@
         __syncthreads();
 #pragma unroll
         for (int t = 0; t < 32; ++t) *(LAS unsigned*)(lds + (32 * th + t) * 1024 + 4 * cp) = cvt_pk_bf16(acc[t].x, acc[t].y);
+        {
+            const int c8 = tid & 63, tg = tid >> 6;
+            float w0[8], w1[8], w2[8];
+            { const float* dw = A.d_w_dw; OPAQUE_S(dw); const float* wp = dw + 8 * c8;
+              const f32x4 a0 = *(const f32x4*)wp, a1 = *(const f32x4*)(wp + 4), b0 = *(const f32x4*)(wp + 512), b1 = *(const f32x4*)(wp + 516), c0 = *(const f32x4*)(wp + 1024), c1 = *(const f32x4*)(wp + 1028);
+#pragma unroll
+              for (int j = 0; j < 4; ++j) { w0[j] = a0[j]; w0[4 + j] = a1[j]; w1[j] = b0[j]; w1[4 + j] = b1[j]; w2[j] = c0[j]; w2[4 + j] = c1[j]; } }
+#pragma unroll 1
+            for (int rd = 0; rd < 2; ++rd) {
+                const int tk0 = 8 * tg + 4 * rd;
+                const bf16_t* zp = Z + (size_t)(t0 + tk0) * ODD_IN + 1024 + 8 * c8;
+                u32x4 rc[6], rx[6], rb[4];
+#pragma unroll
+                for (int i = 0; i < 6; ++i) { const int rel = i - 2; rc[i] = (u32x4){0u, 0u, 0u, 0u}; rx[i] = (u32x4){0u, 0u, 0u, 0u};
+                    if (pos0 + tk0 + rel >= 0) { rc[i] = *(const u32x4*)(zp + (long)rel * ODD_IN + 512); rx[i] = *(const u32x4*)(zp + (long)rel * ODD_IN + 1024); } }
+#pragma unroll
+                for (int i = 0; i < 4; ++i) rb[i] = *(const u32x4*)(zp + (long)i * ODD_IN);
+                float p[6][8];
+#pragma unroll
+                for (int i = 0; i < 6; ++i) { float c[8], x[8]; unpack8(rc[i], c); unpack8(rx[i], x);
+#pragma unroll
+                    for (int j = 0; j < 8; ++j) p[i][j] = c[j] * x[j]; }
+#pragma unroll
+                for (int i = 0; i < 4; ++i) {
+                    float bg[8], o[8]; unpack8(rb[i], bg);
+#pragma unroll
+                    for (int j = 0; j < 8; ++j) o[j] = bg[j] * (w0[j] * p[i][j] + w1[j] * p[i + 1][j] + w2[j] * p[i + 2][j]);
+                    *(u32x4*)(Y + (size_t)(t0 + tk0 + i) * D + 512 + 8 * c8) = pack8(o);
+                }
+            }
+        }
         __syncthreads();
         {
-            float lg[8], lb[8];
-            { const f32x4 g0 = *(const f32x4*)(A.c_ln_g + 8 * lane), g1 = *(const f32x4*)(A.c_ln_g + 8 * lane + 4), b0 = *(const f32x4*)(A.c_ln_b + 8 * lane), b1 = *(const f32x4*)(A.c_ln_b + 8 * lane + 4);
-#pragma unroll
-              for (int j = 0; j < 4; ++j) { lg[j] = g0[j]; lg[4 + j] = g1[j]; lb[j] = b0[j]; lb[4 + j] = b1[j]; } }
-#pragma unroll 2
-            for (int tt = 0; tt < 8; ++tt) {
-                const int tok = 8 * w + tt;
-                float v[8]; unpack8(*(const LAS u32x4*)(lds + tok * 1024 + lane * 16), v);
-                float s = ((v[0] + v[1]) + (v[2] + v[3])) + ((v[4] + v[5]) + (v[6] + v[7]));
-                const float mu = wave_sum(s) * (1.0f / 512.0f);
-                float q = 0.f;
-#pragma unroll
-                for (int j = 0; j < 8; ++j) { v[j] -= mu; q += v[j] * v[j]; }
-                const float rstd = rsqrtf(wave_sum(q) * (1.0f / 512.0f) + EPS);
-#pragma unroll
-                for (int j = 0; j < 8; ++j) v[j] = silu_f(v[j] * rstd * lg[j] + lb[j]);
-                *(u32x4*)(Y + (size_t)(t0 + tok) * D + 8 * lane) = pack8(v);
-            }
-        }
-        {
-            const int c8 = tid & 63, tsub = tid >> 6;
-            float w0[8], w1[8], w2[8];
-            { const float* wp = A.d_w_dw + 8 * c8;
-              const f32x4 a0 = *(const f32x4*)wp, a1 = *(const f32x4*)(wp + 4), b0 = *(const f32x4*)(wp + 512), b1 = *(const f32x4*)(wp + 516), c0 = *(const f32x4*)(wp + 1024), c1 = *(const f32x4*)(wp + 1028);
-#pragma unroll
-              for (int j = 0; j < 4; ++j) { w0[j] = a0[j]; w0[4 + j] = a1[j]; w1[j] = b0[j]; w1[4 + j] = b1[j]; w2[j] = c0[j]; w2[4 + j] = c1[j]; } }
-#pragma unroll 2
-            for (int it = 0; it < 8; ++it) {
-                const int tok = it * 8 + tsub; const int row = t0 + tok; const int pos = pos0 + tok;
-                const bf16_t* zp = Z + (size_t)row * ODD_IN + 1024 + 8 * c8;
-                float bg[8], c[8], xi[8], p[8], o[8];
-                unpack8(*(const u32x4*)zp, bg);
-                unpack8(*(const u32x4*)(zp + 512), c); unpack8(*(const u32x4*)(zp + 1024), xi);
-#pragma unroll
-                for (int j = 0; j < 8; ++j) o[j] = w2[j] * (c[j] * xi[j]);
-                if (pos >= 1) { unpack8(*(const u32x4*)(zp - ODD_IN + 512), c); unpack8(*(const u32x4*)(zp - ODD_IN + 1024), xi);
-#pragma unroll
-                    for (int j = 0; j < 8; ++j) o[j] += w1[j] * (c[j] * xi[j]); }
-                if (pos >= 2) { unpack8(*(const u32x4*)(zp - 2 * ODD_IN + 512), c); unpack8(*(const u32x4*)(zp - 2 * ODD_IN + 1024), xi);
-#pragma unroll
-                    for (int j = 0; j < 8; ++j) o[j] += w0[j] * (c[j] * xi[j]); }
-#pragma unroll
-                for (int j = 0; j < 8; ++j) p[j] = bg[j] * o[j];
-                *(u32x4*)(Y + (size_t)row * D + 512 + 8 * c8) = pack8(p);
+            f32x4 lg[4][2], lb[4][2]; const float* lgp = A.c_ln_g; const float* lbp = A.c_ln_b; OPAQUE_S(lgp); OPAQUE_S(lbp);
+#pragma unroll
+            for (int j = 0; j < 4; ++j) { lg[j][0] = *(const f32x4*)(lgp + 128 * j + 8 * fr); lg[j][1] = *(const f32x4*)(lgp + 128 * j + 8 * fr + 4);
+                                          lb[j][0] = *(const f32x4*)(lbp + 128 * j + 8 * fr); lb[j][1] = *(const f32x4*)(lbp + 128 * j + 8 * fr + 4); }
+#pragma unroll
+            for (int r = 0; r < 2; ++r) {
+                const int tok = 8 * w + 4 * r + fq;
+                float v[4][8]; float s = 0.f, q = 0.f;
+#pragma unroll
+                for (int j = 0; j < 4; ++j) { unpack8(*(const LAS u32x4*)(lds + tok * 1024 + (128 * j + 8 * fr) * 2), v[j]);
+#pragma unroll
+                    for (int e = 0; e < 8; ++e) { s += v[j][e]; q += v[j][e] * v[j][e]; } }
+                s = seg16_sum(s); q = seg16_sum(q);
+                const float mu = s * (1.0f / 512.0f); const float var = fmaxf(q * (1.0f / 512.0f) - mu * mu, 0.f); const float rstd = rsqrtf(var + EPS);
+#pragma unroll
+                for (int j = 0; j < 4; ++j) {
+                    float o[8];
+#pragma unroll
+                    for (int e = 0; e < 4; ++e) { o[e] = silu_f((v[j][e] - mu) * rstd * lg[j][0][e] + lb[j][0][e]); o[4 + e] = silu_f((v[j][4 + e] - mu) * rstd * lg[j][1][e] + lb[j][1][e]); }
+                    *(u32x4*)(Y + (size_t)(t0 + tok) * D + 128 * j + 8 * fr) = pack8(o);
+                }
             }
         }
         __syncthreads();
@@ -648,15 +746,21 @@
     f32x4 gg[4];
 #pragma unroll
     for (int j = 0; j < 4; ++j) gg[j] = *((const f32x4*)A.final_norm_g + 2 * lane + 128 * (j >> 1) + (j & 1));
-    for (int m = gw; m < M_TOK; m += NGW) {
-        const float rs = row_rstd(ss, m);
-        const u32x4* xr = (const u32x4*)(xb + (size_t)m * D) + lane;
-        f32x4* orow = (f32x4*)(A.out + (size_t)m * D);
-#pragma unroll
-        for (int hh = 0; hh < 2; ++hh) {
-            float v[8]; unpack8(xr[64 * hh], v);
-            orow[128 * hh + 2 * lane] = (f32x4){v[0], v[1], v[2], v[3]} * rs * gg[2 * hh];
-            orow[128 * hh + 2 * lane + 1] = (f32x4){v[4], v[5], v[6], v[7]} * rs * gg[2 * hh + 1];
+    for (int m0 = gw * 4; m0 < M_TOK; m0 += NGW * 4) {
+        float part[4]; u32x4 raw[4][2];
+#pragma unroll
+        for (int r = 0; r < 4; ++r) { part[r] = ss[(size_t)(m0 + r) * 16 + (lane & 15)];
+            raw[r][0] = *((const u32x4*)(xb + (size_t)(m0 + r) * D) + lane); raw[r][1] = *((const u32x4*)(xb + (size_t)(m0 + r) * D) + lane + 64); }
+#pragma unroll
+        for (int r = 0; r < 4; ++r) {
+            const float rs = rsqrtf(seg16_sum(part[r]) * (1.0f / 1024.0f) + EPS);
+            f32x4* orow = (f32x4*)(A.out + (size_t)(m0 + r) * D);
+#pragma unroll
+            for (int hh = 0; hh < 2; ++hh) {
+                float v[8]; unpack8(raw[r][hh], v);
+                orow[128 * hh + 2 * lane] = (f32x4){v[0], v[1], v[2], v[3]} * rs * gg[2 * hh];
+                orow[128 * hh + 2 * lane + 1] = (f32x4){v[4], v[5], v[6], v[7]} * rs * gg[2 * hh + 1];
+            }
         }
     }
 }
```

Measured after the change: 1.613 ms. 7.4% less time.
